# Kernel tuning notes

Measured on AMD Instinct MI355X. Metric: run time of the kernel, lower is better.

The kernel has to match this reference:

```python
"""One inference step (1 layer) of a hybrid decoder trunk whose token-mixing width is split into
two parallel head groups (Hymba-style): an mLSTM matrix-memory group (xLSTM) and a gated linear
attention group (GLA). Both groups read the same RMSNorm-ed input through ONE combined input
projection and are merged by ONE output projection. The channel mixer is a squared-ReLU MLP,
followed by a Gemma-3n style gated per-layer input embedding, and a final RMSNorm.

Inputs
  x_prompt (BATCH, SEQ, D_MODEL), x_sample (DEC_BATCH, DEC_SEQ, D_MODEL)
  p_prompt (DEPTH, BATCH, SEQ, D_PLE), p_sample (DEPTH, DEC_BATCH, DEC_SEQ, D_PLE)
  state_mlstm_C (DEPTH, DEC_BATCH, M_HEADS, M_DH, M_DH)   stabilised matrix memory C~ = C*exp(-m), layout [dk, dv]
  state_mlstm_n (DEPTH, DEC_BATCH, M_HEADS, M_DH)         stabilised normaliser n~
  state_mlstm_m (DEPTH, DEC_BATCH, M_HEADS)               running-max stabiliser m
  state_conv    (DEPTH, DEC_BATCH, CONV_W-1, 2*M_WIDTH)   last pre-conv mLSTM q/k rows
  state_gla_S   (DEPTH, DEC_BATCH, G_HEADS, G_DK, G_DV)   GLA matrix state
  weights (leading DEPTH axis except g_final)

Output tuple
  (y_prompt (BATCH, SEQ, D_MODEL), y_sample (DEC_BATCH, DEC_SEQ, D_MODEL),
   new_C_prompt (DEPTH, BATCH, M_HEADS, M_DH, M_DH), new_n_prompt (DEPTH, BATCH, M_HEADS, M_DH),
   new_m_prompt (DEPTH, BATCH, M_HEADS), new_conv_prompt (DEPTH, BATCH, CONV_W-1, 2*M_WIDTH),
   new_S_prompt (DEPTH, BATCH, G_HEADS, G_DK, G_DV),
   new_C_sample, new_n_sample, new_m_sample, new_conv_sample, new_S_sample  (same with DEC_BATCH))
"""
import math
import jax, jax.numpy as jnp
from jax import lax
import numpy as np

D_MODEL = 1024
BATCH = 8
SEQ = 2048
DEPTH = 1
DEC_BATCH = 128
DEC_SEQ = 1

M_HEADS = 4
M_DH = 128
M_WIDTH = M_HEADS * M_DH
G_HEADS = 4
G_DK = 64
G_DV = 128
G_KW = G_HEADS * G_DK
G_VW = G_HEADS * G_DV
G_RANK = 16
G_TAU = 16.0
MIX_WIDTH = M_WIDTH + G_VW
CONV_W = 4
QK_CONV = 2 * M_WIDTH
D_FF = 4 * D_MODEL
D_PLE = 256
CHUNK = 64
EPS = 1e-6
F_BIAS = 3.0
IN_SIZES = (QK_CONV, M_WIDTH, M_WIDTH, M_HEADS, M_HEADS, G_KW, G_KW, G_VW, G_VW, G_RANK)
D_IN = sum(IN_SIZES)


def rmsnorm(x, g):
    xf = x.astype(jnp.float32)
    y = xf * lax.rsqrt(jnp.mean(xf * xf, axis=-1, keepdims=True) + EPS)
    return (y * g.astype(jnp.float32)).astype(x.dtype)


def headnorm(h, g):
    B, T, H, d = h.shape
    y = h * lax.rsqrt(jnp.mean(h * h, axis=-1, keepdims=True) + EPS)
    return y.reshape(B, T, H * d) * g.astype(jnp.float32)


def to_heads(a, H):
    B, T, _ = a.shape
    return a.reshape(B, T, H, -1).transpose(0, 2, 1, 3).astype(jnp.float32)


def causal_conv(x, buf, w, b):
    T = x.shape[1]
    xpad = jnp.concatenate([buf.astype(x.dtype), x], axis=1)
    y = b
    for j in range(CONV_W):
        y = y + xpad[:, j:j + T] * w[j]
    return jax.nn.silu(y), xpad[:, -(CONV_W - 1):]


def split_chunks(a, nc, L):
    return jnp.moveaxis(a.reshape(a.shape[:2] + (nc, L) + a.shape[3:]), 2, 0)


def mlstm_chunked(q, k, v, ig, lf, C0, n0, m0):
    """Chunkwise-parallel stabilised mLSTM, exact w.r.t. the per-token recurrence
    C_t = f_t C_{t-1} + exp(i_t) k_t v_t^T, n_t = f_t n_{t-1} + exp(i_t) k_t,
    m_t = max(log f_t + m_{t-1}, i_t), h_t = C_t^T q_t / max(|n_t.q_t|, 1).
    q,k,v: (B,H,T,d); ig, lf: (B,H,T); C0 (B,H,d,d), n0 (B,H,d), m0 (B,H)."""
    B, H, T, d = q.shape
    L = math.gcd(T, CHUNK)
    nc = T // L
    causal = jnp.tril(jnp.ones((L, L), dtype=bool))

    def step(carry, inp):
        C, n, m = carry
        qc, kc, vc, ic, fc = inp
        b = jnp.cumsum(fc, axis=-1)
        D = jnp.where(causal, b[..., :, None] - b[..., None, :] + ic[..., None, :], -jnp.inf)
        inter = b + m[..., None]
        m_out = jnp.maximum(inter, jnp.max(D, axis=-1))
        s = jnp.einsum('bhtd,bhsd->bhts', qc, kc) * jnp.exp(D - m_out[..., None])
        scale = jnp.exp(inter - m_out)
        num = scale[..., None] * jnp.einsum('bhtd,bhde->bhte', qc, C) + jnp.einsum('bhts,bhse->bhte', s, vc)
        den = scale * jnp.einsum('bhtd,bhd->bht', qc, n) + jnp.sum(s, axis=-1)
        h = num / jnp.maximum(jnp.abs(den), jnp.exp(-m_out))[..., None]
        bL = b[..., -1]
        dec = bL[..., None] - b + ic
        m_new = jnp.maximum(bL + m, jnp.max(dec, axis=-1))
        wk = jnp.exp(dec - m_new[..., None])
        cs = jnp.exp(bL + m - m_new)
        C_new = cs[..., None, None] * C + jnp.einsum('bhs,bhsd,bhse->bhde', wk, kc, vc)
        n_new = cs[..., None] * n + jnp.einsum('bhs,bhsd->bhd', wk, kc)
        return (C_new, n_new, m_new), h

    xs = (split_chunks(q, nc, L), split_chunks(k, nc, L), split_chunks(v, nc, L),
          split_chunks(ig, nc, L), split_chunks(lf, nc, L))
    (C, n, m), hs = lax.scan(step, (C0, n0, m0), xs)
    h = jnp.moveaxis(hs, 0, 2).reshape(B, H, T, v.shape[-1])
    return h, C, n, m


def gla_chunked(q, k, v, la, S0):
    """Chunkwise gated linear attention, exact w.r.t. S_t = diag(alpha_t) S_{t-1} + k_t v_t^T,
    o_t = S_t^T q_t. q,k,la: (B,H,T,dk); v: (B,H,T,dv); S0: (B,H,dk,dv)."""
    B, H, T, dk = q.shape
    L = math.gcd(T, CHUNK)
    nc = T // L
    causal = jnp.tril(jnp.ones((L, L), dtype=bool))

    def step(S, inp):
        qc, kc, vc, lc = inp
        bc = jnp.cumsum(lc, axis=-2)
        rel = jnp.where(causal[..., None], bc[..., :, None, :] - bc[..., None, :, :], -jnp.inf)
        A = jnp.einsum('bhtd,bhsd,bhtsd->bhts', qc, kc, jnp.exp(rel))
        o = jnp.einsum('bhtd,bhde->bhte', qc * jnp.exp(bc), S) + jnp.einsum('bhts,bhse->bhte', A, vc)
        bL = bc[..., -1:, :]
        S_new = jnp.exp(bL[..., 0, :])[..., None] * S + jnp.einsum('bhsd,bhse->bhde', kc * jnp.exp(bL - bc), vc)
        return S_new, o

    xs = (split_chunks(q, nc, L), split_chunks(k, nc, L), split_chunks(v, nc, L), split_chunks(la, nc, L))
    S, os_ = lax.scan(step, S0, xs)
    o = jnp.moveaxis(os_, 0, 2).reshape(B, H, T, v.shape[-1])
    return o, S


def hybrid_mixer(h, buf, C0, n0, m0, S0, w_in, conv_w, conv_b, b_gate, w_a2, b_a, g_mhead, g_ghead, w_out):
    B, T, _ = h.shape
    proj = h @ w_in
    splits = [int(s) for s in np.cumsum(IN_SIZES)[:-1]]
    qk_raw, mv, mo, mi, mf, gq, gk, gv, gr, ga = jnp.split(proj, splits, axis=-1)
    qk, new_buf = causal_conv(qk_raw, buf, conv_w, conv_b)
    mq, mk = jnp.split(qk, 2, axis=-1)
    gates = jnp.concatenate([mi, mf], axis=-1).astype(jnp.float32) + b_gate.astype(jnp.float32)
    ig = gates[..., :M_HEADS].transpose(0, 2, 1)
    lf = jax.nn.log_sigmoid(gates[..., M_HEADS:]).transpose(0, 2, 1)
    hm, C, n, m = mlstm_chunked(to_heads(mq, M_HEADS), to_heads(mk, M_HEADS) * (M_DH ** -0.5),
                                to_heads(mv, M_HEADS), ig, lf,
                                C0.astype(jnp.float32), n0.astype(jnp.float32), m0.astype(jnp.float32))
    hm = headnorm(hm.transpose(0, 2, 1, 3), g_mhead) * jax.nn.sigmoid(mo.astype(jnp.float32))
    la = jax.nn.log_sigmoid(ga.astype(jnp.float32) @ w_a2.astype(jnp.float32) + b_a.astype(jnp.float32)) / G_TAU
    hg, S = gla_chunked(to_heads(gq, G_HEADS) * (G_DK ** -0.5), to_heads(gk, G_HEADS), to_heads(gv, G_HEADS),
                        to_heads(la, G_HEADS), S0.astype(jnp.float32))
    hg = headnorm(hg.transpose(0, 2, 1, 3), g_ghead) * jax.nn.silu(gr.astype(jnp.float32))
    out = jnp.concatenate([hm, hg], axis=-1).astype(h.dtype) @ w_out
    return out, new_buf, C, n, m, S


def layer(x, p, buf, C0, n0, m0, S0, w_in, conv_w, conv_b, b_gate, w_a2, b_a, g_mhead, g_ghead, w_out,
          g_mix, g_mlp, w1, w2, g_ple, w_ple, w_pg):
    a, new_buf, C, n, m, S = hybrid_mixer(rmsnorm(x, g_mix), buf, C0, n0, m0, S0, w_in, conv_w, conv_b,
                                          b_gate, w_a2, b_a, g_mhead, g_ghead, w_out)
    x = x + a
    u = rmsnorm(x, g_mlp) @ w1
    x = x + jnp.square(jax.nn.relu(u)) @ w2
    x = x + (p @ w_ple) * jax.nn.sigmoid(rmsnorm(x, g_ple) @ w_pg)
    return x, new_buf, C, n, m, S


def setup_inputs(seed: int = 0) -> dict:
    key = jax.random.key(seed)
    ks = jax.random.split(key, 32)
    f32 = jnp.float32
    nrm = lambda k, shape, s=1.0: (jax.random.normal(k, shape, f32) * s)
    Dp = DEPTH
    b_gate = jnp.concatenate([nrm(ks[0], (Dp, M_HEADS), 0.1),
                              F_BIAS + nrm(ks[1], (Dp, M_HEADS), 0.1)], axis=-1)
    return {
        "x_prompt": nrm(ks[2], (BATCH, SEQ, D_MODEL)),
        "x_sample": nrm(ks[3], (DEC_BATCH, DEC_SEQ, D_MODEL)),
        "p_prompt": nrm(ks[4], (Dp, BATCH, SEQ, D_PLE)),
        "p_sample": nrm(ks[5], (Dp, DEC_BATCH, DEC_SEQ, D_PLE)),
        "state_mlstm_C": nrm(ks[6], (Dp, DEC_BATCH, M_HEADS, M_DH, M_DH), 0.05),
        "state_mlstm_n": nrm(ks[7], (Dp, DEC_BATCH, M_HEADS, M_DH), 0.1),
        "state_mlstm_m": nrm(ks[8], (Dp, DEC_BATCH, M_HEADS)),
        "state_conv": nrm(ks[9], (Dp, DEC_BATCH, CONV_W - 1, QK_CONV)),
        "state_gla_S": nrm(ks[10], (Dp, DEC_BATCH, G_HEADS, G_DK, G_DV), 0.1),
        "w_in": nrm(ks[11], (Dp, D_MODEL, D_IN), D_MODEL ** -0.5),
        "conv_w": nrm(ks[12], (Dp, CONV_W, QK_CONV), CONV_W ** -0.5),
        "conv_b": nrm(ks[13], (Dp, QK_CONV), 0.02),
        "b_gate": b_gate,
        "w_a2": nrm(ks[14], (Dp, G_RANK, G_KW), G_RANK ** -0.5),
        "b_a": nrm(ks[15], (Dp, G_KW), 0.1),
        "g_mhead": 1.0 + nrm(ks[16], (Dp, M_WIDTH), 0.02),
        "g_ghead": 1.0 + nrm(ks[17], (Dp, G_VW), 0.02),
        "w_out": nrm(ks[18], (Dp, MIX_WIDTH, D_MODEL), MIX_WIDTH ** -0.5),
        "g_mix": 1.0 + nrm(ks[19], (Dp, D_MODEL), 0.02),
        "g_mlp": 1.0 + nrm(ks[20], (Dp, D_MODEL), 0.02),
        "w1": nrm(ks[21], (Dp, D_MODEL, D_FF), D_MODEL ** -0.5),
        "w2": nrm(ks[22], (Dp, D_FF, D_MODEL), D_FF ** -0.5),
        "g_ple": 1.0 + nrm(ks[23], (Dp, D_MODEL), 0.02),
        "w_ple": nrm(ks[24], (Dp, D_PLE, D_MODEL), D_PLE ** -0.5),
        "w_pg": nrm(ks[25], (Dp, D_MODEL, D_MODEL), D_MODEL ** -0.5),
        "g_final": 1.0 + nrm(ks[26], (D_MODEL,), 0.02),
    }


def reference(x_prompt, x_sample, p_prompt, p_sample, state_mlstm_C, state_mlstm_n, state_mlstm_m,
              state_conv, state_gla_S, w_in, conv_w, conv_b, b_gate, w_a2, b_a, g_mhead, g_ghead, w_out,
              g_mix, g_mlp, w1, w2, g_ple, w_ple, w_pg, g_final):
    Bp = x_prompt.shape[0]
    f32 = jnp.float32
    xp, xs = x_prompt, x_sample
    new_p = ([], [], [], [], [])
    new_s = ([], [], [], [], [])
    for i in range(DEPTH):
        w = (w_in[i], conv_w[i], conv_b[i], b_gate[i], w_a2[i], b_a[i], g_mhead[i], g_ghead[i], w_out[i],
             g_mix[i], g_mlp[i], w1[i], w2[i], g_ple[i], w_ple[i], w_pg[i])
        xp, bp, Cp, np_, mp, Sp = layer(xp, p_prompt[i],
                                        jnp.zeros((Bp, CONV_W - 1, QK_CONV), x_prompt.dtype),
                                        jnp.zeros((Bp, M_HEADS, M_DH, M_DH), f32),
                                        jnp.zeros((Bp, M_HEADS, M_DH), f32),
                                        jnp.zeros((Bp, M_HEADS), f32),
                                        jnp.zeros((Bp, G_HEADS, G_DK, G_DV), f32), *w)
        xs, bs, Cs, ns, ms, Ss = layer(xs, p_sample[i], state_conv[i], state_mlstm_C[i], state_mlstm_n[i],
                                       state_mlstm_m[i], state_gla_S[i], *w)
        for lst, val in zip(new_p, (bp, Cp, np_, mp, Sp)):
            lst.append(val)
        for lst, val in zip(new_s, (bs, Cs, ns, ms, Ss)):
            lst.append(val)
    y_prompt = rmsnorm(xp, g_final)
    y_sample = rmsnorm(xs, g_final)
    conv_p, C_p, n_p, m_p, S_p = [jnp.stack(l, axis=0) for l in new_p]
    conv_s, C_s, n_s, m_s, S_s = [jnp.stack(l, axis=0) for l in new_s]
    return (y_prompt, y_sample, C_p, n_p, m_p, conv_p, S_p, C_s, n_s, m_s, conv_s, S_s)
```

## Files before the change

kernel.hip:

```cpp
#include <hip/hip_runtime.h>
#include <cstdio>
#include <cstdint>


namespace pg8 {
#define PG8_LAS __attribute__((address_space(3)))
typedef unsigned short bf16_t;
typedef short bf16x8 __attribute__((ext_vector_type(8)));
typedef float f32x4 __attribute__((ext_vector_type(4)));
typedef unsigned u32x4 __attribute__((ext_vector_type(4)));
constexpr int BM = 256, BK = 64, HALF = 128, HTB = HALF * BK * 2, STAGE_BYTES = 8 * HTB, NXCD = 8, WGM = 4, MP = 16384;

__host__ __device__ __forceinline__ int lds_byte(int r, int c) { const int st = (r >> 4) * 2 + (c >> 5), rr = r & 15, cc = c & 31, ob = rr * 64 + cc * 2; return st * 1024 + (ob ^ (((ob >> 9) & 1) << 5)); }
__host__ __device__ __forceinline__ void stage_rc(int b, int& R, int& C) { const int st = b / 1024, sb = b % 1024, swz = sb ^ (((sb >> 9) & 1) << 5); R = (st >> 1) * 16 + swz / 64; C = (st & 1) * 32 + (swz % 64) / 2; }
__host__ __device__ __forceinline__ int perm32(int rho) { const int n = rho >> 4, i = rho & 15; return 8 * (i >> 2) + 4 * n + (i & 3); }

struct Unit { int pm, pn; };
struct Gemm { const bf16_t* A; const bf16_t* Bt; int M, N, K; };

struct StaticOrder {
    int nM, nN, nwg, G, c;
    __host__ __device__ void init(int M, int N, int G_, int c_) { nM = M / BM; nN = N / BM; nwg = nM * nN; G = G_; c = c_; }
    __host__ __device__ bool next(int i, Unit& u) const {
        const long L = (long)i * G + c; if (L >= nwg) return false;
        int wgid = (int)L; { const int q = nwg / NXCD, r = nwg % NXCD, xcd = wgid % NXCD, off = wgid / NXCD; wgid = (xcd < r ? xcd * (q + 1) : r * (q + 1) + (xcd - r) * q) + off; }
        const int nig = WGM * nN, gid = wgid / nig, fm = gid * WGM, gsz = (nM - fm) < WGM ? (nM - fm) : WGM;
        u.pm = fm + ((wgid % nig) % gsz); u.pn = (wgid % nig) / gsz; return true;
    }
    __device__ __forceinline__ void a_ready(const Unit&) const {}
    __device__ __forceinline__ void done(const Unit&) const {}
};

__device__ __forceinline__ unsigned cvt_pk_bf16(float lo, float hi) { unsigned r; asm volatile("v_cvt_pk_bf16_f32 %0, %1, %2" : "=v"(r) : "v"(lo), "v"(hi)); return r; }


template <class Epi, class Sched, bool ALIGN_EPI = false, bool SP2 = false>
__device__ __forceinline__ void gemm_phase(PG8_LAS unsigned char* lds, const Gemm g, const Sched& S, const Epi& E) {
    int tid_ = threadIdx.x; asm volatile("" : "+v"(tid_));
    const int tid = tid_, wid = __builtin_amdgcn_readfirstlane(tid >> 6), lane = tid & 63, wr = wid >> 2, wc = wid & 3, fr = lane & 15, fq = lane >> 4;
    const int K = g.K, nt = K / BK;
    unsigned voffA[2], voffB[2];
#pragma unroll
    for (int i = 0; i < 2; ++i) { int R, C; stage_rc(tid * 16 + i * 8192, R, C); const int Rb = Epi::PERM ? ((R & ~31) + perm32(R & 31)) : R;
        voffA[i] = (unsigned)(R * K + C) * 2u; voffB[i] = (unsigned)(Rb * K + C) * 2u; }
    const size_t kstep = (size_t)(BK * 2);
    const size_t hstep = (size_t)HALF * K * 2;
    const size_t tstep = 2 * hstep;
    const unsigned ldsw = (unsigned)wid * 1024u;
    const int aoff = lds_byte(wr * 64 + fr, fq * 8), boff = lds_byte(wc * 32 + fr, fq * 8);
#define PG8_SA(b, h) (((b) * 2 + (h)) * HTB)
#define PG8_SB(b, h) ((4 + (b) * 2 + (h)) * HTB)
#define PG8_STAGE(bufoff, gbase, voff) do { _Pragma("unroll") for (int _i = 0; _i < 2; ++_i) \
        __builtin_amdgcn_global_load_lds((const unsigned*)((const char*)(gbase) + (voff)[_i]), (PG8_LAS unsigned*)(lds + (bufoff) + ldsw + _i * 8192), 16, 0, 0); } while (0)
#define PG8_LDA(dst, b, h) do { _Pragma("unroll") for (int m = 0; m < 4; ++m) _Pragma("unroll") for (int k = 0; k < 2; ++k) dst[m][k] = *(const PG8_LAS bf16x8*)(lds + PG8_SA(b, h) + aoff + m * 2048 + k * 1024); } while (0)
#define PG8_LDB(dst, b, h) do { _Pragma("unroll") for (int n = 0; n < 2; ++n) _Pragma("unroll") for (int k = 0; k < 2; ++k) dst[n][k] = *(const PG8_LAS bf16x8*)(lds + PG8_SB(b, h) + boff + n * 2048 + k * 1024); } while (0)
#define PG8_MMA(ai, bj, At, Bt) do { __builtin_amdgcn_s_setprio(1); _Pragma("unroll") for (int m = 0; m < 4; ++m) _Pragma("unroll") for (int n = 0; n < 2; ++n) _Pragma("unroll") for (int k = 0; k < 2; ++k) \
        acc[ai][bj][m][n] = __builtin_amdgcn_mfma_f32_16x16x32_bf16(Bt[n][k], At[m][k], acc[ai][bj][m][n], 0, 0, 0); __builtin_amdgcn_s_setprio(0); } while (0)
#define PG8_WAIT_V(n) asm volatile("s_waitcnt vmcnt(" #n ")" ::: "memory")
#define PG8_WAIT_L(n) asm volatile("s_waitcnt lgkmcnt(" #n ")" ::: "memory")
#define PG8_BAR __builtin_amdgcn_s_barrier()
#define PG8_SCHED __builtin_amdgcn_sched_barrier(0)
    Unit cur, nxt; int ui = 0;
    if (!S.next(0, cur)) return;
    f32x4 acc[2][2][4][2];
#pragma unroll
    for (int a = 0; a < 2; ++a)
#pragma unroll
        for (int b = 0; b < 2; ++b)
#pragma unroll
            for (int m = 0; m < 4; ++m)
#pragma unroll
                for (int n = 0; n < 2; ++n) acc[a][b][m][n] = (f32x4){0.f, 0.f, 0.f, 0.f};
    bf16x8 At[4][2], B0[2][2], B1[2][2];
    const char* cA = (const char*)g.A + (size_t)cur.pm * tstep; const char* cB = (const char*)g.Bt + (size_t)cur.pn * tstep;
    S.a_ready(cur);
    if constexpr (SP2) {
        PG8_STAGE(PG8_SB(0, 0), cB, voffB); PG8_STAGE(PG8_SB(0, 1), cB + hstep, voffB); PG8_STAGE(PG8_SA(0, 0), cA, voffA); PG8_STAGE(PG8_SA(0, 1), cA + hstep, voffA);
        if (wr == 1) PG8_BAR;
        PG8_WAIT_V(2); PG8_BAR;
        PG8_STAGE(PG8_SB(1, 0), cB + kstep, voffB); PG8_STAGE(PG8_SA(1, 0), cA + kstep, voffA); PG8_STAGE(PG8_SB(1, 1), cB + hstep + kstep, voffB);
        PG8_WAIT_V(6); PG8_BAR;
    } else {
        PG8_STAGE(PG8_SB(0, 0), cB, voffB); PG8_STAGE(PG8_SA(0, 0), cA, voffA); PG8_STAGE(PG8_SB(0, 1), cB + hstep, voffB); PG8_STAGE(PG8_SA(0, 1), cA + hstep, voffA);
        if (wr == 1) PG8_BAR;
        PG8_WAIT_V(4); PG8_BAR;
        PG8_STAGE(PG8_SB(1, 0), cB + kstep, voffB); PG8_STAGE(PG8_SA(1, 0), cA + kstep, voffA); PG8_STAGE(PG8_SB(1, 1), cB + hstep + kstep, voffB);
        PG8_WAIT_V(6); PG8_BAR;
    }
    for (;;) {
        const bool has_next = S.next(ui + 1, nxt);
        const char* nA = has_next ? (const char*)g.A + (size_t)nxt.pm * tstep : cA; const char* nB = has_next ? (const char*)g.Bt + (size_t)nxt.pn * tstep : cB;
        for (int t = 0; t < nt; t += 2) {
            const bool last = (t == nt - 2);
            const char* a1 = cA + (size_t)(t + 1) * kstep;
            const char* a2 = last ? nA : cA + (size_t)(t + 2) * kstep; const char* b2 = last ? nB : cB + (size_t)(t + 2) * kstep;
            const char* a3 = a2 + kstep; const char* b3 = b2 + kstep;
            if (last && has_next) S.a_ready(nxt);
            const bool fullm = cur.pm < MP / BM;
            if constexpr (SP2) {
            PG8_LDB(B0, 0, 0); PG8_LDB(B1, 0, 1); PG8_SCHED; PG8_LDA(At, 0, 0); PG8_STAGE(PG8_SA(1, 1), a1 + hstep, voffA);
            PG8_WAIT_V(8); PG8_WAIT_L(0); PG8_BAR; PG8_MMA(0, 0, At, B0); PG8_MMA(0, 1, At, B1); PG8_BAR; PG8_SCHED;
            PG8_LDA(At, 0, 1); PG8_STAGE(PG8_SB(0, 0), b2, voffB); PG8_STAGE(PG8_SB(0, 1), b2 + hstep, voffB); PG8_STAGE(PG8_SA(0, 0), a2, voffA);
            PG8_WAIT_V(8); PG8_WAIT_L(0); PG8_BAR; if (fullm) { PG8_MMA(1, 0, At, B0); PG8_MMA(1, 1, At, B1); } PG8_BAR; PG8_SCHED;
            PG8_LDB(B0, 1, 0); PG8_LDB(B1, 1, 1); PG8_SCHED; PG8_LDA(At, 1, 0); PG8_STAGE(PG8_SA(0, 1), a2 + hstep, voffA);
            PG8_WAIT_V(8); PG8_WAIT_L(0); PG8_BAR; PG8_MMA(0, 0, At, B0); PG8_MMA(0, 1, At, B1); PG8_BAR; PG8_SCHED;
            PG8_LDA(At, 1, 1); PG8_STAGE(PG8_SB(1, 0), b3, voffB); PG8_STAGE(PG8_SB(1, 1), b3 + hstep, voffB); PG8_STAGE(PG8_SA(1, 0), a3, voffA);
            PG8_WAIT_V(8); PG8_WAIT_L(0); PG8_BAR; if (fullm) { PG8_MMA(1, 0, At, B0); PG8_MMA(1, 1, At, B1); } PG8_BAR; PG8_SCHED;
            } else {
            PG8_LDB(B0, 0, 0); PG8_SCHED; PG8_LDA(At, 0, 0); PG8_STAGE(PG8_SA(1, 1), a1 + hstep, voffA);
            PG8_WAIT_L(8); PG8_BAR; PG8_WAIT_L(0); PG8_MMA(0, 0, At, B0); PG8_BAR; PG8_SCHED;
            PG8_LDB(B1, 0, 1); PG8_STAGE(PG8_SB(0, 0), b2, voffB);
            PG8_BAR; PG8_WAIT_L(0); PG8_MMA(0, 1, At, B1); PG8_BAR;
            PG8_LDA(At, 0, 1); PG8_STAGE(PG8_SA(0, 0), a2, voffA);
            PG8_BAR; PG8_WAIT_L(0); PG8_MMA(1, 0, At, B0); PG8_BAR; PG8_SCHED;
            PG8_STAGE(PG8_SB(0, 1), b2 + hstep, voffB);
            PG8_WAIT_V(6); PG8_BAR; PG8_MMA(1, 1, At, B1); PG8_BAR;
            PG8_LDB(B0, 1, 0); PG8_SCHED; PG8_LDA(At, 1, 0); PG8_STAGE(PG8_SA(0, 1), a2 + hstep, voffA);
            PG8_WAIT_L(8); PG8_BAR; PG8_WAIT_L(0); PG8_MMA(0, 0, At, B0); PG8_BAR; PG8_SCHED;
            PG8_LDB(B1, 1, 1); PG8_STAGE(PG8_SB(1, 0), b3, voffB);
            PG8_BAR; PG8_WAIT_L(0); PG8_MMA(0, 1, At, B1); PG8_BAR;
            PG8_LDA(At, 1, 1); PG8_STAGE(PG8_SA(1, 0), a3, voffA);
            PG8_BAR; PG8_WAIT_L(0); PG8_MMA(1, 0, At, B0); PG8_BAR; PG8_SCHED;
            PG8_STAGE(PG8_SB(1, 1), b3 + hstep, voffB);
            PG8_WAIT_V(6); PG8_BAR; PG8_MMA(1, 1, At, B1); PG8_BAR;
            }
        }
        if constexpr (ALIGN_EPI) { if (wr == 0) PG8_BAR; }
        if constexpr (!Epi::AFTER_DRAIN) { E(acc, cur, wr, wc, fr, fq); S.done(cur); }
        if (!has_next) break;
#pragma unroll
        for (int a = 0; a < 2; ++a)
#pragma unroll
            for (int b = 0; b < 2; ++b)
#pragma unroll
                for (int m = 0; m < 4; ++m)
#pragma unroll
                    for (int n = 0; n < 2; ++n) acc[a][b][m][n] = (f32x4){0.f, 0.f, 0.f, 0.f};
        cur = nxt; cA = nA; cB = nB; ++ui;
        if constexpr (ALIGN_EPI) { if (wr == 1) PG8_BAR; }
    }
    PG8_WAIT_V(0);
    if constexpr (!ALIGN_EPI) { if (wr == 0) PG8_BAR; }
    PG8_BAR;
    if constexpr (Epi::AFTER_DRAIN) { E.fused(acc, cur, wr, wc, fr, fq, lds, wid, lane); S.done(cur); }
#undef PG8_SA
#undef PG8_SB
#undef PG8_STAGE
#undef PG8_LDA
#undef PG8_LDB
#undef PG8_MMA
#undef PG8_WAIT_V
#undef PG8_WAIT_L
#undef PG8_BAR
#undef PG8_SCHED
}
}

#ifndef PG8_SP2
#define PG8_SP2 true
#endif
#ifndef PG8_ALIGN
#define PG8_ALIGN true
#endif

constexpr int NWAVES = 8;
constexpr int D = 1024, SEQ = 2048, NB = 8, MP = NB * SEQ  , MSMP = 128  , MV = MP + MSMP  , MR = 16640  ;
constexpr int FF = 4096, DPLE = 256, NCH = SEQ / 64  ;
constexpr int PS = 3840;
constexpr int C_MQ = 0, C_MK = 512, C_MV = 1024, C_MO = 1536, C_GQ = 2048, C_GK = 2304, C_GV = 2560, C_GR = 3072, C_SM = 3584;
constexpr float EPS = 1e-6f;
constexpr size_t O_YP = 0, O_YS = 16777216, O_CP = 16908288, O_NP = 17432576, O_MP = 17436672, O_CVP = 17436704, O_SP = 17461280,
                 O_CS = 17723424, O_NS = 26112032, O_MS = 26177568, O_CVS = 26178080, O_SS = 26571296;
constexpr size_t MiB = 1u << 20;
constexpr size_t WS_CTL = 0, CTL_ZERO_BYTES = 1 * MiB;
constexpr size_t CTL_BAR_B = 16384, CTL_SS1_B = 262144, CTL_SS2_B = 393216, CTL_SS3_B = 524288;
constexpr size_t WS_WIN = 1 * MiB, WS_WOUT = 9 * MiB, WS_W1 = 11 * MiB, WS_W2 = 19 * MiB, WS_WPG = 27 * MiB, WS_WPLE = 29 * MiB;
constexpr size_t WS_PB = 30 * MiB, WS_NC = 39 * MiB, WS_MC = WS_NC + 512 * 1024, WS_R1 = 40 * MiB, WS_R2 = 73 * MiB, WS_CSM = 195 * MiB, WS_CSG = 227 * MiB;
constexpr size_t WS_X1B = WS_R2, WS_U = 106 * MiB, WS_PP = 106 * MiB, WS_END = 247 * MiB;
static_assert(WS_R2 + (size_t)MR * PS * 2 <= WS_CSM && WS_R1 + (size_t)MR * D * 2 <= WS_R2 && WS_U + (size_t)MR * FF * 2 <= WS_END && WS_X1B + (size_t)MR * D * 2 <= WS_U && WS_PB + (size_t)MR * DPLE * 2 <= WS_NC, "ws map");
constexpr size_t SC_QP = 0, SC_KW = (size_t)MP * 512, SC_QG = (size_t)MP * 1024, SC_KG = (size_t)MP * 1280;
static_assert((SC_KG + (size_t)MP * 256) * 2 <= (size_t)MP * D * 4, "P2 scratch inside y_prompt");
constexpr size_t WS_GA = 244 * MiB, WS_GB = WS_GA + 256 * 1024, WS_EBL = WS_GB + 256 * 1024, WS_PMX = WS_EBL + 256 * 1024, WS_BLS = WS_PMX + 4096;
constexpr int LDS_BYTES = 147456, MISC_OFF = LDS_BYTES - 256;

#define GAS __attribute__((address_space(1)))
#define LAS __attribute__((address_space(3)))
typedef unsigned short bf16;
typedef unsigned v4u __attribute__((ext_vector_type(4)));
typedef unsigned v2u __attribute__((ext_vector_type(2)));
typedef float f32x4 __attribute__((ext_vector_type(4)));
typedef short bf16x8 __attribute__((ext_vector_type(8)));
typedef GAS unsigned gu32;
#define RLX_AGENT __ATOMIC_RELAXED, __HIP_MEMORY_SCOPE_AGENT
#define LDS_WAIT() asm volatile("s_waitcnt lgkmcnt(0)" ::: "memory")
#define VM_WAIT() asm volatile("s_waitcnt vmcnt(0)" ::: "memory")
#define LBAR() do { asm volatile("s_waitcnt lgkmcnt(0)" ::: "memory"); __builtin_amdgcn_s_barrier(); asm volatile("" ::: "memory"); } while (0)
__device__ __forceinline__ unsigned f2bf(float f) { unsigned u = __builtin_bit_cast(unsigned, f); return (u + 0x7fffu + ((u >> 16) & 1u)) >> 16; }
__device__ __forceinline__ unsigned pk2(float lo, float hi) { unsigned r; asm volatile("v_cvt_pk_bf16_f32 %0, %1, %2" : "=v"(r) : "v"(lo), "v"(hi)); return r; }
__device__ __forceinline__ float bf2f(unsigned b) { return __builtin_bit_cast(float, b << 16); }
__device__ __forceinline__ float bflo(unsigned w) { return __builtin_bit_cast(float, w << 16); }
__device__ __forceinline__ float bfhi(unsigned w) { return __builtin_bit_cast(float, w & 0xffff0000u); }
__device__ __forceinline__ float logsig(float x) { return fminf(x, 0.f) - __logf(1.f + __expf(-fabsf(x))); }
__device__ __forceinline__ float sigmoidf(float x) { return __builtin_amdgcn_rcpf(1.f + __expf(-x)); }
__device__ __forceinline__ float rsqrt_fast(float x) { return __builtin_amdgcn_rsqf(x); }

#define XB_TMO      128
#define XB_XCNT(j)  (256  + 64 * (j))
#define XB_XSUB(j)  (1280 + 64 * (j))
#define XB_XGEN(j)  (2304 + 64 * (j))
#define XB_TOP      3328
#define XB_TOPGEN   3392
#define XCD_BAR_WORDS 3456
#define XB_SPIN_CAP (1u << 22)
__device__ __forceinline__ unsigned xb_ld(unsigned* p)              { return __hip_atomic_load(p, __ATOMIC_RELAXED, __HIP_MEMORY_SCOPE_AGENT); }
__device__ __forceinline__ unsigned xb_add(unsigned* p, unsigned v) { return __hip_atomic_fetch_add(p, v, __ATOMIC_RELAXED, __HIP_MEMORY_SCOPE_AGENT); }
__device__ __forceinline__ unsigned xb_xcc_id() { return (unsigned)__builtin_amdgcn_s_getreg((3 << 11) | 20) & 0xFu; }
#define XB_SPIN(cond, bar) do { unsigned _sp = 0; while (cond) { __builtin_amdgcn_s_sleep(1); \
    if ((++_sp & 255u) == 0u) { if (xb_ld(&(bar)[XB_TMO])) break; if (_sp > XB_SPIN_CAP) { atomicAdd(&(bar)[XB_TMO], 1u); break; } } } } while (0)
struct XcdBarrier { unsigned* bar; unsigned x; volatile LAS unsigned* st; };
__device__ __forceinline__ XcdBarrier xcd_barrier_post(unsigned* bar, volatile LAS unsigned* st) {
    XcdBarrier b; b.bar = bar; b.x = xb_xcc_id(); b.st = st;
    if (threadIdx.x == 0) (void)xb_add(&bar[XB_XCNT(b.x)], 1u);
    return b;
}
__device__ __forceinline__ void xcd_barrier_complete(unsigned* bar, unsigned x, unsigned& nloc, unsigned& nx) {
    const unsigned G = gridDim.x * gridDim.y * gridDim.z;
    unsigned sum, cnt, mine, sp = 0u;
    for (;;) {
        sum = 0u; cnt = 0u; mine = 0u;
#pragma unroll
        for (unsigned j = 0; j < 16; ++j) { const unsigned c = xb_ld(&bar[XB_XCNT(j)]); sum += c; cnt += (c > 0u) ? 1u : 0u; mine = (j == x) ? c : mine; }
        if (sum == G) break;
        __builtin_amdgcn_s_sleep(1);
        if ((++sp & 255u) == 0u) { if (xb_ld(&bar[XB_TMO])) break; if (sp > XB_SPIN_CAP) { atomicAdd(&bar[XB_TMO], 1u); break; } }
    }
    nloc = mine > 0u ? mine : 1u; nx = cnt > 0u ? cnt : 1u;
}
__device__ __forceinline__ void xcd_barrier(const XcdBarrier& b) {
    asm volatile("s_waitcnt vmcnt(0)" ::: "memory");
    __syncthreads();
    if (threadIdx.x == 0) {
        unsigned* bar = b.bar;
        __builtin_amdgcn_s_waitcnt(0);
        unsigned nloc = b.st[0], nx = b.st[1];
        if (nloc == 0u) { xcd_barrier_complete(bar, b.x, nloc, nx); b.st[0] = nloc; b.st[1] = nx; }
        const unsigned old = xb_add(&bar[XB_XSUB(b.x)], 1u);
        const unsigned gen = old / nloc;
        if (old + 1u == (gen + 1u) * nloc) {
            __builtin_amdgcn_fence(__ATOMIC_RELEASE, "agent");
            asm volatile("s_waitcnt vmcnt(0)" ::: "memory");
            const unsigned og = xb_add(&bar[XB_TOP], 1u);
            const unsigned tg = og / nx;
            if (og + 1u == (tg + 1u) * nx) xb_add(&bar[XB_TOPGEN], 1u);
            else XB_SPIN(xb_ld(&bar[XB_TOPGEN]) == tg, bar);
            __builtin_amdgcn_fence(__ATOMIC_ACQUIRE, "agent");
            xb_add(&bar[XB_XGEN(b.x)], 1u);
            asm volatile("s_waitcnt vmcnt(0)" ::: "memory");
        } else {
            XB_SPIN(xb_ld(&bar[XB_XGEN(b.x)]) == gen, bar);
            __builtin_amdgcn_fence(__ATOMIC_ACQUIRE, "agent");
            asm volatile("s_waitcnt vmcnt(0)" ::: "memory");
        }
    }
    __syncthreads();
}

struct Args { const float* in[26]; float* out; unsigned char* ws; int ph_lo, ph_hi, li, pad; };
typedef const Args __attribute__((address_space(4))) CArgs;
struct Frame {
    LAS unsigned char* lds;
    char* ldsg;
    int G;
    CArgs* a;
};
#define F_TID ((int)threadIdx.x)
#define F_LANE ((int)(threadIdx.x & 63))
#define F_WAVE (__builtin_amdgcn_readfirstlane((int)(threadIdx.x >> 6)))
#define IN_F(k) (F.a->in[k])
#define X_P IN_F(0)
#define X_S IN_F(1)
#define P_P IN_F(2)
#define P_S IN_F(3)
#define ST_C IN_F(4)
#define ST_N IN_F(5)
#define ST_M IN_F(6)
#define ST_CONV IN_F(7)
#define ST_S IN_F(8)
#define W_IN IN_F(9)
#define CONV_W IN_F(10)
#define CONV_B IN_F(11)
#define B_GATE CONSTF(IN_F(12))
#define W_A2 CONSTF(IN_F(13))
#define B_A CONSTF(IN_F(14))
#define G_MHEAD IN_F(15)
#define G_GHEAD IN_F(16)
#define W_OUT IN_F(17)
#define G_MIX IN_F(18)
#define G_MLP IN_F(19)
#define W1 IN_F(20)
#define W2 IN_F(21)
#define G_PLE IN_F(22)
#define W_PLE IN_F(23)
#define W_PG IN_F(24)
#define G_FINAL IN_F(25)
typedef const float __attribute__((address_space(4))) cfloat;
#define CONSTF(p) ((cfloat*)(unsigned long long)(p))
#define OUTP (F.a->out)
#define WSB (F.a->ws)
#define WIN_T ((bf16*)(WSB + WS_WIN))
#define WOUT_T ((bf16*)(WSB + WS_WOUT))
#define W1_T ((bf16*)(WSB + WS_W1))
#define W2_T ((bf16*)(WSB + WS_W2))
#define WPG_T ((bf16*)(WSB + WS_WPG))
#define WPLE_T ((bf16*)(WSB + WS_WPLE))
#define PBUF ((bf16*)(WSB + WS_PB))
#define R1B ((bf16*)(WSB + WS_R1))
#define PROJ ((bf16*)(WSB + WS_R2))
#define X1B ((bf16*)(WSB + WS_X1B))
#define UBUF ((bf16*)(WSB + WS_U))
#define CSM ((bf16*)(WSB + WS_CSM))
#define CSG ((bf16*)(WSB + WS_CSG))
#define NCS ((float*)(WSB + WS_NC))
#define MCS ((float*)(WSB + WS_MC))
#define SS1 ((float*)(WSB + CTL_SS1_B))
#define SS2 ((float*)(WSB + CTL_SS2_B))
#define SS3 ((float*)(WSB + CTL_SS3_B))
#define PPB ((bf16*)(WSB + WS_PP))
#define GA_A ((float*)(WSB + WS_GA))
#define GA_B ((float*)(WSB + WS_GB))
#define EBLG ((float*)(WSB + WS_EBL))
#define PMXG ((float*)(WSB + WS_PMX))
#define BLSG ((float*)(WSB + WS_BLS))
#define SCR ((bf16*)OUTP)

__device__ __forceinline__ float wave_sum(float v) {
#pragma unroll
    for (int o = 1; o < 64; o <<= 1) v += __shfl_xor(v, o);
    return v;
}
__device__ __forceinline__ float wave_max(float v) {
#pragma unroll
    for (int o = 1; o < 64; o <<= 1) v = fmaxf(v, __shfl_xor(v, o));
    return v;
}
template <int CTRL, int ROWMASK> __device__ __forceinline__ float dpp_f(float idv, float v) {
    return __builtin_bit_cast(float, __builtin_amdgcn_update_dpp(__builtin_bit_cast(int, idv), __builtin_bit_cast(int, v), CTRL, ROWMASK, 0xf, false));
}
__device__ __forceinline__ float wave_scan_sum(float v, int) {
    v += dpp_f<0x111, 0xf>(0.f, v); v += dpp_f<0x112, 0xf>(0.f, v); v += dpp_f<0x114, 0xf>(0.f, v); v += dpp_f<0x118, 0xf>(0.f, v);
    v += dpp_f<0x142, 0xa>(0.f, v); v += dpp_f<0x143, 0xc>(0.f, v);
    return v;
}
__device__ __forceinline__ float wave_scan_max(float v, int) {
    const float ninf = -__builtin_inff();
    v = fmaxf(v, dpp_f<0x111, 0xf>(ninf, v)); v = fmaxf(v, dpp_f<0x112, 0xf>(ninf, v)); v = fmaxf(v, dpp_f<0x114, 0xf>(ninf, v)); v = fmaxf(v, dpp_f<0x118, 0xf>(ninf, v));
    v = fmaxf(v, dpp_f<0x142, 0xa>(ninf, v)); v = fmaxf(v, dpp_f<0x143, 0xc>(ninf, v));
    return v;
}

__device__ __forceinline__ int win_src_col(int np) {
    if (np < 2048) return np;
    if (np < 3584) return np + 8;
    const int j = np - 3584;
    if (j < 8) return 2048 + j;
    if (j < 24) return 3592 + (j - 8);
    return -1;
}
template <int MODE>
__device__ __forceinline__ void p0_transpose_item(const float* W, int K, int N, bf16* WT, const float* gain, LAS float* scr, int item, int nblk, int lane) {
    const int kb = item / nblk, nb = item % nblk, k0 = 64 * kb, n0 = 32 * nb;
    if (MODE == 1 && n0 >= 3584) {
        const int src = win_src_col(n0 + (lane & 31));
#pragma unroll 8
        for (int i = 0; i < 32; ++i) { const int kk = 2 * i + (lane >> 5); float v = 0.f; if (src >= 0) v = W[(size_t)(k0 + kk) * N + src] * gain[k0 + kk]; scr[kk * 33 + (lane & 31)] = v; }
    } else {
        const int s0 = (MODE == 1 && n0 >= 2048) ? n0 + 8 : n0; const float cs = (MODE == 1 && n0 >= C_GQ && n0 < C_GK) ? 0.125f : 1.f;
        const int n4 = lane & 7, kq = lane >> 3;
        f32x4 v[8];
#pragma unroll
        for (int i = 0; i < 8; ++i) v[i] = *(const f32x4*)(W + (size_t)(k0 + kq + 8 * i) * N + s0 + 4 * n4);
#pragma unroll
        for (int i = 0; i < 8; ++i) { const int kk = kq + 8 * i; const float gsc = gain ? gain[k0 + kk] * cs : cs; LAS float* d = scr + kk * 33 + 4 * n4;
            d[0] = v[i][0] * gsc; d[1] = v[i][1] * gsc; d[2] = v[i][2] * gsc; d[3] = v[i][3] * gsc; }
    }
    LDS_WAIT(); asm volatile("" ::: "memory");
    const int c = lane & 7;
#pragma unroll
    for (int j = 0; j < 4; ++j) { const int n = (lane >> 3) + 8 * j; const LAS float* s = scr + (8 * c) * 33 + n;
        v4u o; o.x = pk2(s[0 * 33], s[1 * 33]); o.y = pk2(s[2 * 33], s[3 * 33]); o.z = pk2(s[4 * 33], s[5 * 33]); o.w = pk2(s[6 * 33], s[7 * 33]);
        *(GAS v4u*)(WT + (size_t)(n0 + n) * K + k0 + 8 * c) = o; }
    LDS_WAIT(); asm volatile("" ::: "memory");
}
__device__ __forceinline__ void p0_prologue(Frame& F) {
    LAS float* scr = (LAS float*)(F.lds + F_WAVE * 16384);
    const int gw = blockIdx.x * NWAVES + F_WAVE, NGW = F.G * NWAVES, lane = F_LANE;
    for (int m0 = gw; m0 < MV; m0 += 4 * NGW) {
        f32x4 v[4][4]; f32x4 pv[4];
#pragma unroll
        for (int q = 0; q < 4; ++q) { const int m = m0 + q * NGW; if (m < MV) {
            const float* xrow = m < MP ? X_P + (size_t)m * D : X_S + (size_t)(m - MP) * D; const float* prow = m < MP ? P_P + (size_t)m * DPLE : P_S + (size_t)(m - MP) * DPLE;
#pragma unroll
            for (int j = 0; j < 4; ++j) v[q][j] = __builtin_nontemporal_load((const GAS f32x4*)xrow + lane + 64 * j);
            pv[q] = __builtin_nontemporal_load((const GAS f32x4*)prow + lane); } }
#pragma unroll
        for (int q = 0; q < 4; ++q) { const int m = m0 + q * NGW; if (m < MV) {
            float s = 0.f;
#pragma unroll
            for (int j = 0; j < 4; ++j) s += (v[q][j].x * v[q][j].x + v[q][j].y * v[q][j].y) + (v[q][j].z * v[q][j].z + v[q][j].w * v[q][j].w);
            const float r = rsqrt_fast(wave_sum(s) * (1.f / D) + EPS);
            GAS unsigned long long* o8 = (GAS unsigned long long*)(R1B + (size_t)m * D) + lane;
#pragma unroll
            for (int j = 0; j < 4; ++j) o8[64 * j] = (unsigned long long)pk2(v[q][j].x * r, v[q][j].y * r) | ((unsigned long long)pk2(v[q][j].z * r, v[q][j].w * r) << 32);
            ((GAS unsigned long long*)(PBUF + (size_t)m * DPLE))[lane] = (unsigned long long)pk2(pv[q].x, pv[q].y) | ((unsigned long long)pk2(pv[q].z, pv[q].w) << 32); } }
    }
    constexpr int NB_IN = PS / 32, I_IN = (D / 64) * NB_IN;
    for (int it = gw; it < I_IN; it += NGW) p0_transpose_item<1>(W_IN, D, 3608, WIN_T, G_MIX, scr, it, NB_IN, lane);
}
__device__ __forceinline__ void late_weight_copies(Frame& F, int wg, int nwg) {
    LAS float* scr = (LAS float*)(F.lds + F_WAVE * 16384);
    const int gw = wg * NWAVES + F_WAVE, NGW = nwg * NWAVES, lane = F_LANE;
    constexpr int NB_D = D / 32, NB_FF = FF / 32;
    constexpr int I_OUT = (D / 64) * NB_D, I_1 = (D / 64) * NB_FF, I_2 = (FF / 64) * NB_D, I_PG = I_OUT, I_PLE = (DPLE / 64) * NB_D;
    constexpr int NITEMS = I_OUT + I_1 + I_2 + I_PG + I_PLE;
    for (int it = gw; it < NITEMS; it += NGW) {
        int r = it;
        if (r < I_OUT) { p0_transpose_item<0>(W_OUT, D, D, WOUT_T, nullptr, scr, r, NB_D, lane); continue; } r -= I_OUT;
        if (r < I_1) { p0_transpose_item<0>(W1, D, FF, W1_T, G_MLP, scr, r, NB_FF, lane); continue; } r -= I_1;
        if (r < I_2) { p0_transpose_item<0>(W2, FF, D, W2_T, nullptr, scr, r, NB_D, lane); continue; } r -= I_2;
        if (r < I_PG) { p0_transpose_item<0>(W_PG, D, D, WPG_T, G_PLE, scr, r, NB_D, lane); continue; } r -= I_PG;
        p0_transpose_item<0>(W_PLE, DPLE, D, WPLE_T, nullptr, scr, r, NB_D, lane);
    }
}

struct EpiProj {
    static constexpr bool PERM = true, AFTER_DRAIN = false;
    bf16* O; int ldc;
    __device__ __forceinline__ void operator()(const f32x4 (&acc)[2][2][4][2], const pg8::Unit& u, int wr, int wc, int fr, int fq) const {
        const int row0 = u.pm * 256 + wr * 64 + fr, col0 = u.pn * 256 + wc * 32 + 8 * fq;
#pragma unroll
        for (int ai = 0; ai < 2; ++ai)
#pragma unroll
            for (int m = 0; m < 4; ++m) { bf16* rowp = O + (size_t)(row0 + ai * 128 + m * 16) * ldc + col0;
#pragma unroll
                for (int bj = 0; bj < 2; ++bj) { const f32x4 v0 = acc[ai][bj][m][0], v1 = acc[ai][bj][m][1];
                    v4u w; w.x = pg8::cvt_pk_bf16(v0[0], v0[1]); w.y = pg8::cvt_pk_bf16(v0[2], v0[3]); w.z = pg8::cvt_pk_bf16(v1[0], v1[1]); w.w = pg8::cvt_pk_bf16(v1[2], v1[3]);
                    *(v4u*)(rowp + bj * 128) = w; } }
    }
};
template <bool RES_BF16> struct EpiRes {
    static constexpr bool PERM = true, AFTER_DRAIN = false;
    const void* res; bf16* ob; float* ss; const float* rsq;
    __device__ __forceinline__ void operator()(const f32x4 (&acc)[2][2][4][2], const pg8::Unit& u, int wr, int wc, int fr, int fq) const {
        const int row0 = u.pm * 256 + wr * 64 + fr, col0 = u.pn * 256 + wc * 32 + 8 * fq;
#pragma unroll
        for (int ai = 0; ai < 2; ++ai)
#pragma unroll
            for (int m = 0; m < 4; ++m) { const int row = row0 + ai * 128 + m * 16;
                const size_t off = (size_t)row * D + col0;
                float s = 0.f, q = 1.f;
                if constexpr (RES_BF16) q = __builtin_amdgcn_rcpf(rsq[row] * (1.f / D) + EPS);
#pragma unroll
                for (int bj = 0; bj < 2; ++bj) {
                    f32x4 r0, r1;
                    if constexpr (RES_BF16) { const v4u rw = *(const v4u*)((const bf16*)res + off + bj * 128);
                        r0 = (f32x4){bflo(rw.x), bfhi(rw.x), bflo(rw.y), bfhi(rw.y)}; r1 = (f32x4){bflo(rw.z), bfhi(rw.z), bflo(rw.w), bfhi(rw.w)}; }
                    else { r0 = *(const f32x4*)((const float*)res + off + bj * 128); r1 = *(const f32x4*)((const float*)res + off + bj * 128 + 4); }
                    const f32x4 v0 = RES_BF16 ? acc[ai][bj][m][0] * q + r0 : acc[ai][bj][m][0] + r0, v1 = RES_BF16 ? acc[ai][bj][m][1] * q + r1 : acc[ai][bj][m][1] + r1;
                    v4u w; w.x = pg8::cvt_pk_bf16(v0[0], v0[1]); w.y = pg8::cvt_pk_bf16(v0[2], v0[3]); w.z = pg8::cvt_pk_bf16(v1[0], v1[1]); w.w = pg8::cvt_pk_bf16(v1[2], v1[3]);
                    *(v4u*)(ob + off + bj * 128) = w;
                    s += (v0[0] * v0[0] + v0[1] * v0[1]) + (v0[2] * v0[2] + v0[3] * v0[3]) + (v1[0] * v1[0] + v1[1] * v1[1]) + (v1[2] * v1[2] + v1[3] * v1[3]);
                }
                s += __shfl_xor(s, 16); s += __shfl_xor(s, 32);
                if (fq == 0) atomicAdd(ss + row, s);
                asm volatile("" ::: "memory"); }
    }
};
struct EpiU {
    static constexpr bool PERM = true, AFTER_DRAIN = false;
    bf16* O;
    __device__ __forceinline__ void operator()(const f32x4 (&acc)[2][2][4][2], const pg8::Unit& u, int wr, int wc, int fr, int fq) const {
        const int row0 = u.pm * 256 + wr * 64 + fr, col0 = u.pn * 256 + wc * 32 + 8 * fq;
#pragma unroll
        for (int ai = 0; ai < 2; ++ai)
#pragma unroll
            for (int m = 0; m < 4; ++m) { const int row = row0 + ai * 128 + m * 16;
                bf16* rowp = O + (size_t)row * FF + col0;
#pragma unroll
                for (int bj = 0; bj < 2; ++bj) { f32x4 v0 = acc[ai][bj][m][0], v1 = acc[ai][bj][m][1];
#pragma unroll
                    for (int j = 0; j < 4; ++j) { v0[j] = fmaxf(v0[j], 0.f); v1[j] = fmaxf(v1[j], 0.f); }
                    v0 = v0 * v0; v1 = v1 * v1;
                    v4u w; w.x = pg8::cvt_pk_bf16(v0[0], v0[1]); w.y = pg8::cvt_pk_bf16(v0[2], v0[3]); w.z = pg8::cvt_pk_bf16(v1[0], v1[1]); w.w = pg8::cvt_pk_bf16(v1[2], v1[3]);
                    *(v4u*)(rowp + bj * 128) = w; } }
    }
};
struct EpiPle {
    static constexpr bool PERM = true, AFTER_DRAIN = false;
    const bf16* x2b; const bf16* Pp; bf16* x3b; const float* ss2; float* ss3;
    __device__ __forceinline__ void operator()(const f32x4 (&acc)[2][2][4][2], const pg8::Unit& u, int wr, int wc, int fr, int fq) const {
        const int row0 = u.pm * 256 + wr * 64 + fr, col0 = u.pn * 256 + wc * 32 + 8 * fq;
#pragma unroll
        for (int ai = 0; ai < 2; ++ai)
#pragma unroll
            for (int m = 0; m < 4; ++m) { const int row = row0 + ai * 128 + m * 16;
                const float r = rsqrt_fast(ss2[row] * (1.f / D) + EPS);
                float s = 0.f;
#pragma unroll
                for (int bj = 0; bj < 2; ++bj) {
                    const size_t off = (size_t)row * D + col0 + bj * 128;
                    const v4u pw = *(const v4u*)(Pp + off), xw = *(const v4u*)(x2b + off);
                    unsigned o[4];
#pragma unroll
                    for (int n = 0; n < 2; ++n) {
                        const float p0[4] = {bflo(pw[2 * n]), bfhi(pw[2 * n]), bflo(pw[2 * n + 1]), bfhi(pw[2 * n + 1])};
                        const float x0[4] = {bflo(xw[2 * n]), bfhi(xw[2 * n]), bflo(xw[2 * n + 1]), bfhi(xw[2 * n + 1])};
                        float v0[4];
#pragma unroll
                        for (int j = 0; j < 4; ++j) v0[j] = x0[j] + p0[j] * sigmoidf(acc[ai][bj][m][n][j] * r);
                        o[2 * n] = pg8::cvt_pk_bf16(v0[0], v0[1]); o[2 * n + 1] = pg8::cvt_pk_bf16(v0[2], v0[3]);
                        s += (v0[0] * v0[0] + v0[1] * v0[1]) + (v0[2] * v0[2] + v0[3] * v0[3]);
                    }
                    *(v4u*)(x3b + off) = (v4u){o[0], o[1], o[2], o[3]};
                    asm volatile("" ::: "memory");
                }
                s += __shfl_xor(s, 16); s += __shfl_xor(s, 32);
                if (fq == 0) atomicAdd(ss3 + row, s);
                asm volatile("" ::: "memory"); }
    }
};

constexpr size_t CTL_PCNT_B = 655360, WS_XBUF = 246 * MiB;
struct EpiPleFinal {
    static constexpr bool PERM = true, AFTER_DRAIN = true;
    const bf16* x2b; const bf16* Pp; float* y; const float* ss2; const float* gfin; float* xbuf; unsigned* cnt;
    __device__ __forceinline__ void fused(f32x4 (&acc)[2][2][4][2], const pg8::Unit& u, int wr, int wc, int fr, int fq, LAS unsigned char* lds, int wid, int lane) const {
        LAS float* Pt = (LAS float*)lds;
        LAS float* St = (LAS float*)(lds + 4096);
        const int lrow0 = wr * 64 + fr, col0 = u.pn * 256 + wc * 32 + 8 * fq;
#pragma unroll
        for (int ai = 0; ai < 2; ++ai)
#pragma unroll
            for (int m = 0; m < 4; ++m) { const int lrow = lrow0 + ai * 128 + m * 16, row = u.pm * 256 + lrow;
                const float r = rsqrt_fast(ss2[row] * (1.f / D) + EPS);
                float s = 0.f;
#pragma unroll
                for (int bj = 0; bj < 2; ++bj) {
                    const size_t off = (size_t)row * D + col0 + bj * 128;
                    const v4u pw = *(const v4u*)(Pp + off), xw = *(const v4u*)(x2b + off);
#pragma unroll
                    for (int n = 0; n < 2; ++n) {
                        const float p0[4] = {bflo(pw[2 * n]), bfhi(pw[2 * n]), bflo(pw[2 * n + 1]), bfhi(pw[2 * n + 1])};
                        const float x0[4] = {bflo(xw[2 * n]), bfhi(xw[2 * n]), bflo(xw[2 * n + 1]), bfhi(xw[2 * n + 1])};
#pragma unroll
                        for (int j = 0; j < 4; ++j) { const float v = x0[j] + p0[j] * sigmoidf(acc[ai][bj][m][n][j] * r); acc[ai][bj][m][n][j] = v; s += v * v; }
                    }
                    asm volatile("" ::: "memory");
                }
                s += __shfl_xor(s, 16); s += __shfl_xor(s, 32);
                if (fq == 0) Pt[lrow * 4 + wc] = s; }
        asm volatile("s_waitcnt lgkmcnt(0)" ::: "memory"); __builtin_amdgcn_s_barrier(); asm volatile("" ::: "memory");
        const int prow = wid * 32 + (lane & 31);
        if (lane < 32) { const f32x4 p4 = *(const LAS f32x4*)(Pt + prow * 4);
            __hip_atomic_store(xbuf + ((size_t)u.pm * 256 + prow) * 4 + u.pn, (p4[0] + p4[1]) + (p4[2] + p4[3]), __ATOMIC_RELAXED, __HIP_MEMORY_SCOPE_AGENT); }
        asm volatile("s_waitcnt vmcnt(0)" ::: "memory");
        if (lane == 0) __hip_atomic_fetch_add(cnt + 64 * u.pm, 1u, __ATOMIC_RELAXED, __HIP_MEMORY_SCOPE_AGENT);
        if (wid == 0) {
            unsigned sp = 0;
            while ((unsigned)__builtin_amdgcn_readfirstlane(__hip_atomic_load(cnt + 64 * u.pm, __ATOMIC_RELAXED, __HIP_MEMORY_SCOPE_AGENT)) < 32u) { __builtin_amdgcn_s_sleep(2); if (++sp > (1u << 22)) break; }
            __builtin_amdgcn_fence(__ATOMIC_ACQUIRE, "agent");
        }
        asm volatile("s_waitcnt vmcnt(0) lgkmcnt(0)" ::: "memory"); __builtin_amdgcn_s_barrier(); asm volatile("" ::: "memory");
        if (lane < 32) { const float* sl = xbuf + ((size_t)u.pm * 256 + prow) * 4; float t = 0.f;
#pragma unroll
            for (int q = 0; q < 4; ++q) t += __hip_atomic_load(sl + q, __ATOMIC_RELAXED, __HIP_MEMORY_SCOPE_AGENT);
            St[prow] = rsqrt_fast(t * (1.f / D) + EPS); }
        asm volatile("s_waitcnt lgkmcnt(0)" ::: "memory"); __builtin_amdgcn_s_barrier(); asm volatile("" ::: "memory");
        f32x4 gf[2][2];
#pragma unroll
        for (int bj = 0; bj < 2; ++bj)
#pragma unroll
            for (int n = 0; n < 2; ++n) gf[bj][n] = *(const f32x4*)(gfin + col0 + bj * 128 + 4 * n);
#pragma unroll
        for (int ai = 0; ai < 2; ++ai)
#pragma unroll
            for (int m = 0; m < 4; ++m) { const int lrow = lrow0 + ai * 128 + m * 16; const float rs = St[lrow];
                float* yp = y + (size_t)(u.pm * 256 + lrow) * D + col0;
#pragma unroll
                for (int bj = 0; bj < 2; ++bj)
#pragma unroll
                    for (int n = 0; n < 2; ++n) *(f32x4*)(yp + bj * 128 + 4 * n) = acc[ai][bj][m][n] * rs * gf[bj][n]; }
        asm volatile("s_waitcnt lgkmcnt(0)" ::: "memory"); __builtin_amdgcn_s_barrier(); asm volatile("" ::: "memory");
    }
};

__device__ __forceinline__ f32x4 mfma16(bf16x8 a, bf16x8 b, f32x4 c) { return __builtin_amdgcn_mfma_f32_16x16x32_bf16(a, b, c, 0, 0, 0); }
__device__ __forceinline__ bf16x8 lds_frag(const char* p) { return *(const bf16x8*)p; }
constexpr int TS = 144;
constexpr int QS_P = 272;
constexpr float KSCALE = 0.08838834764831845f;

__device__ __forceinline__ void p2p_item(Frame& F, int b, int c) {
    float* WKL = (float*)F.ldsg;
    const int tid = F_TID, lane = F_LANE, w = F_WAVE;
    const size_t row0 = (size_t)b * SEQ + c * 64;
    const bf16* P = PROJ;
    if (w < 4) { const int h = w, bh = b * 4 + h; const size_t row = row0 + lane;
        const float ig = bf2f(P[row * PS + C_SM + h]) + B_GATE[h], lf = logsig(bf2f(P[row * PS + C_SM + 4 + h]) + B_GATE[4 + h]);
        const float bc = wave_scan_sum(lf, lane), a = ig - bc; const float pmax = wave_max(a);
        GA_A[(size_t)bh * SEQ + c * 64 + lane] = a; GA_B[(size_t)bh * SEQ + c * 64 + lane] = bc;
        if (lane == 63) { PMXG[bh * NCH + c] = pmax; BLSG[bh * NCH + c] = bc; }
        WKL[h * 64 + lane] = __expf(a - pmax) * KSCALE; }
    {
      constexpr int GP = 528;
      char* QL = F.ldsg + 1024; char* KL = QL + 64 * GP;
#pragma unroll
      for (int i = 0; i < 4; ++i) { const int pc = tid + 512 * i, r_ = pc >> 5, c16 = pc & 31;
          *(v4u*)(QL + r_ * GP + 16 * c16) = *(const v4u*)(P + (row0 + r_) * PS + C_GQ + 8 * c16); *(v4u*)(KL + r_ * GP + 16 * c16) = *(const v4u*)(P + (row0 + r_) * PS + C_GK + 8 * c16); }
      const int hg = w >> 1, d0 = 32 * (w & 1), bh = b * 4 + hg, colb = hg * 64 + d0; const size_t row = row0 + lane;
      const v4u ga0 = *(const v4u*)(P + row * PS + C_SM + 8), ga1 = *(const v4u*)(P + row * PS + C_SM + 16);
      float ga[16];
#pragma unroll
      for (int i = 0; i < 4; ++i) { ga[2 * i] = bflo(ga0[i]); ga[2 * i + 1] = bfhi(ga0[i]); ga[8 + 2 * i] = bflo(ga1[i]); ga[8 + 2 * i + 1] = bfhi(ga1[i]); }
      cfloat* wa = W_A2 + colb; cfloat* ba = B_A + colb; float* ebl = EBLG + (size_t)(bh * NCH + c) * 64 + d0;
      unsigned* myq = (unsigned*)(QL + lane * GP + 2 * colb); unsigned* myk = (unsigned*)(KL + lane * GP + 2 * colb);
      LBAR();
#pragma unroll 1
      for (int j = 0; j < 16; ++j) {
          float z0 = ba[2 * j], z1 = ba[2 * j + 1];
#pragma unroll
          for (int q = 0; q < 16; ++q) { z0 += ga[q] * wa[q * 256 + 2 * j]; z1 += ga[q] * wa[q * 256 + 2 * j + 1]; }
          const float b0 = wave_scan_sum(logsig(z0) * (1.f / 16.f), lane), b1 = wave_scan_sum(logsig(z1) * (1.f / 16.f), lane);
          if (lane == 63) { ebl[2 * j] = __expf(b0); ebl[2 * j + 1] = __expf(b1); }
          const unsigned qw = myq[j], kw = myk[j];
          myq[j] = pk2(bflo(qw) * __expf(b0), bfhi(qw) * __expf(b1)); myk[j] = pk2(bflo(kw) * __expf(-b0), bfhi(kw) * __expf(-b1));
      }
      LBAR();
#pragma unroll
      for (int i = 0; i < 4; ++i) { const int pc = tid + 512 * i, r_ = pc >> 5, c16 = pc & 31;
          *(v4u*)(SCR + SC_QG + (row0 + r_) * 256 + 8 * c16) = *(const v4u*)(QL + r_ * GP + 16 * c16); *(v4u*)(SCR + SC_KG + (row0 + r_) * 256 + 8 * c16) = *(const v4u*)(KL + r_ * GP + 16 * c16); } }
    {
      const int isk = tid >> 8, pc = tid & 255, h = pc >> 6, ch = isk * 512 + 2 * pc;
      float cw[4][2], cb[2];
#pragma unroll
      for (int j = 0; j < 4; ++j) { cw[j][0] = CONV_W[j * 1024 + ch]; cw[j][1] = CONV_W[j * 1024 + ch + 1]; }
      cb[0] = CONV_B[ch]; cb[1] = CONV_B[ch + 1];
      const bf16* src = P + row0 * PS + (isk ? C_MK : C_MQ) + 2 * pc;
      bf16* dst = SCR + (isk ? SC_KW : SC_QP) + row0 * 512 + 2 * pc;
      unsigned cur[19], nxt[16];
#pragma unroll
      for (int i = 0; i < 3; ++i) cur[i] = (c > 0) ? *(const unsigned*)(src + (long)(i - 3) * PS) : 0u;
#pragma unroll
      for (int i = 0; i < 16; ++i) nxt[i] = *(const unsigned*)(src + (long)i * PS);
#pragma unroll 1
      for (int gq = 0; gq < 4; ++gq) {
#pragma unroll
          for (int i = 0; i < 16; ++i) cur[3 + i] = nxt[i];
          if (gq < 3) {
#pragma unroll
              for (int i = 0; i < 16; ++i) nxt[i] = *(const unsigned*)(src + (long)(16 * (gq + 1) + i) * PS);
          }
#pragma unroll
          for (int i = 0; i < 16; ++i) { float a0 = cb[0], a1 = cb[1];
#pragma unroll
              for (int j = 0; j < 4; ++j) { a0 += cw[j][0] * bflo(cur[i + j]); a1 += cw[j][1] * bfhi(cur[i + j]); }
              a0 = a0 * sigmoidf(a0); a1 = a1 * sigmoidf(a1);
              if (isk) { const float wk = WKL[h * 64 + 16 * gq + i]; a0 *= wk; a1 *= wk; }
              *(unsigned*)(dst + (size_t)(16 * gq + i) * 512) = pk2(a0, a1); }
#pragma unroll
          for (int i = 0; i < 3; ++i) cur[i] = cur[16 + i];
      } }
    LBAR();
}

constexpr int NCI = 2;
__device__ __forceinline__ void chain_mlstm(Frame& F, int b, int h, int sl) {
    char* L = F.ldsg;
    constexpr int KT_B = 64 * TS, VT_B = 128 * TS, NP_B = 16 * 64 * 4, BUF_B = KT_B + VT_B + NP_B;
    float* PM = (float*)(L + NCI * BUF_B); float* BLs = PM + 32; float* MCc = BLs + 32; float* CSs = MCc + 40; float* E2s = CSs + 32;
    const int tid = F_TID, lane = F_LANE, w = F_WAVE, r = lane & 15, g = lane >> 4;
    const int bh = b * 4 + h; const size_t rowb = (size_t)b * SEQ;
    if (tid < 32) { PM[tid] = PMXG[bh * NCH + tid]; BLs[tid] = BLSG[bh * NCH + tid]; }
    __syncthreads();
    if (tid == 0) { float m = 0.f; for (int c = 0; c < NCH; ++c) { const float M = fmaxf(m, PM[c]); MCc[c] = m; CSs[c] = __expf(m - M); E2s[c] = __expf(PM[c] - M); m = BLs[c] + M; } MCc[32] = m; }
    __syncthreads();
    const int dpk = tid & 31, tg = tid >> 5, dpv = tid & 63, sg = tid >> 6;
    const int dt = w & 3, eb = 4 * (w >> 2);
    f32x4 acc[4];
#pragma unroll
    for (int i = 0; i < 4; ++i) acc[i] = (f32x4){0.f, 0.f, 0.f, 0.f};
    float nst = 0.f;
    unsigned krq[NCI][4], vrq[NCI][8];
    const bf16* kbase = SCR + SC_KW + (rowb + 4 * tg) * 512 + h * 128 + 64 * sl + 2 * dpk; const bf16* vbase = PROJ + (rowb + 8 * sg) * PS + C_MV + h * 128 + 2 * dpv;
#pragma unroll
    for (int q = 0; q < NCI; ++q) {
#pragma unroll
        for (int i = 0; i < 4; ++i) krq[q][i] = *(const unsigned*)(kbase + (size_t)(64 * q + i) * 512);
#pragma unroll
        for (int i = 0; i < 8; ++i) vrq[q][i] = *(const unsigned*)(vbase + (size_t)(64 * q + i) * PS);
    }
    for (int c0 = 0; c0 < NCH; c0 += NCI) {
#pragma unroll
        for (int q = 0; q < NCI; ++q) { char* KT = L + q * BUF_B; char* VT = KT + KT_B; float* NP = (float*)(VT + VT_B);
            const unsigned* kr = krq[q]; const unsigned* vr = vrq[q];
            *(v2u*)(KT + (2 * dpk) * TS + 8 * tg) = (v2u){(kr[0] & 0xffffu) | (kr[1] << 16), (kr[2] & 0xffffu) | (kr[3] << 16)};
            *(v2u*)(KT + (2 * dpk + 1) * TS + 8 * tg) = (v2u){(kr[0] >> 16) | (kr[1] & 0xffff0000u), (kr[2] >> 16) | (kr[3] & 0xffff0000u)};
            NP[tg * 64 + 2 * dpk] = (bflo(kr[0]) + bflo(kr[1])) + (bflo(kr[2]) + bflo(kr[3])); NP[tg * 64 + 2 * dpk + 1] = (bfhi(kr[0]) + bfhi(kr[1])) + (bfhi(kr[2]) + bfhi(kr[3]));
            unsigned v0p[4], v1p[4];
#pragma unroll
            for (int i = 0; i < 8; i += 2) { v0p[i >> 1] = (vr[i] & 0xffffu) | (vr[i + 1] << 16); v1p[i >> 1] = (vr[i] >> 16) | (vr[i + 1] & 0xffff0000u); }
            *(v4u*)(VT + (2 * dpv) * TS + 16 * sg) = (v4u){v0p[0], v0p[1], v0p[2], v0p[3]};
            *(v4u*)(VT + (2 * dpv + 1) * TS + 16 * sg) = (v4u){v1p[0], v1p[1], v1p[2], v1p[3]}; }
        if (c0 + NCI < NCH) {
#pragma unroll
            for (int q = 0; q < NCI; ++q) {
#pragma unroll
                for (int i = 0; i < 4; ++i) krq[q][i] = *(const unsigned*)(kbase + (size_t)(64 * (c0 + NCI + q) + i) * 512);
#pragma unroll
                for (int i = 0; i < 8; ++i) vrq[q][i] = *(const unsigned*)(vbase + (size_t)(64 * (c0 + NCI + q) + i) * PS);
            }
        }
        LBAR();
        f32x4 ta[NCI][4];
#pragma unroll
        for (int q = 0; q < NCI; ++q) { const char* KT = L + q * BUF_B; const char* VT = KT + KT_B;
#pragma unroll
            for (int i = 0; i < 4; ++i) ta[q][i] = (f32x4){0.f, 0.f, 0.f, 0.f};
#pragma unroll
            for (int kk = 0; kk < 2; ++kk) {
                const bf16x8 af = lds_frag(KT + (16 * dt + r) * TS + (32 * kk + 8 * g) * 2);
#pragma unroll
                for (int i = 0; i < 4; ++i) ta[q][i] = mfma16(af, lds_frag(VT + (16 * (eb + i) + r) * TS + (32 * kk + 8 * g) * 2), ta[q][i]);
            } }
#pragma unroll
        for (int q = 0; q < NCI; ++q) { const int c = c0 + q;
            { bf16* cst = CSM + (size_t)(bh * NCH + c) * 16384;
#pragma unroll
              for (int i = 0; i < 4; ++i)
                  *(v2u*)(cst + ((eb + i) * 8 + 4 * sl + dt) * 256 + r * 16 + 4 * g) = (v2u){pg8::cvt_pk_bf16(acc[i][0], acc[i][1]), pg8::cvt_pk_bf16(acc[i][2], acc[i][3])};
              if (tid < 64) NCS[(size_t)(bh * NCH + c) * 128 + 64 * sl + tid] = nst;
              if (tid == 0 && sl == 0) MCS[bh * NCH + c] = MCc[c]; }
            const float cs = CSs[c], e2 = E2s[c];
            if (tid < 64) { const float* NP = (const float*)(L + q * BUF_B + KT_B + VT_B); float s = 0.f;
#pragma unroll
                for (int k = 0; k < 16; ++k) s += NP[k * 64 + tid];
                nst = cs * nst + e2 * s; }
#pragma unroll
            for (int i = 0; i < 4; ++i) acc[i] = acc[i] * cs + ta[q][i] * e2; }
        LBAR();
    }
    { float* Co = OUTP + O_CP + (size_t)bh * 16384;
#pragma unroll
      for (int i = 0; i < 4; ++i)
#pragma unroll
          for (int j = 0; j < 4; ++j) Co[(64 * sl + 16 * dt + 4 * g + j) * 128 + 16 * (eb + i) + r] = acc[i][j];
      if (tid < 64) OUTP[O_NP + (size_t)bh * 128 + 64 * sl + tid] = nst;
      if (tid == 0 && sl == 0) OUTP[O_MP + bh] = MCc[32]; }
    __syncthreads();
}

__device__ __forceinline__ void chain_gla(Frame& F, int b, int hg, int sl) {
    char* L = F.ldsg;
    constexpr int KT_B = 32 * TS, VT_B = 128 * TS, BUF_B = KT_B + VT_B;
    const int tid = F_TID, lane = F_LANE, w = F_WAVE, r = lane & 15, g = lane >> 4;
    const int bh = b * 4 + hg; const size_t rowb = (size_t)b * SEQ;
    const int dpv = tid & 63, sg = tid >> 6;
    const int dt = w & 1, eb = 2 * (w >> 1);
    f32x4 acc[2];
    acc[0] = (f32x4){0.f, 0.f, 0.f, 0.f}; acc[1] = acc[0];
    v2u k4q[NCI]; f32x4 ebq[NCI]; unsigned vrq[NCI][8];
    const bf16* kbase = SCR + SC_KG + (rowb + lane) * 256 + hg * 64 + 32 * sl + 4 * w; const bf16* vbase = PROJ + (rowb + 8 * sg) * PS + C_GV + hg * 128 + 2 * dpv;
    const float* ebase = EBLG + (size_t)bh * NCH * 64 + 32 * sl + 16 * dt + 4 * g;
#pragma unroll
    for (int q = 0; q < NCI; ++q) { k4q[q] = *(const v2u*)(kbase + (size_t)(64 * q) * 256); ebq[q] = *(const f32x4*)(ebase + q * 64);
#pragma unroll
        for (int i = 0; i < 8; ++i) vrq[q][i] = *(const unsigned*)(vbase + (size_t)(64 * q + i) * PS); }
    for (int c0 = 0; c0 < NCH; c0 += NCI) {
        f32x4 eb4[NCI];
#pragma unroll
        for (int q = 0; q < NCI; ++q) { char* KT = L + q * BUF_B; char* VT = KT + KT_B; const v2u k4 = k4q[q]; const unsigned* vr = vrq[q]; eb4[q] = ebq[q];
            *(bf16*)(KT + (4 * w + 0) * TS + 2 * lane) = (bf16)(k4[0] & 0xffffu); *(bf16*)(KT + (4 * w + 1) * TS + 2 * lane) = (bf16)(k4[0] >> 16);
            *(bf16*)(KT + (4 * w + 2) * TS + 2 * lane) = (bf16)(k4[1] & 0xffffu); *(bf16*)(KT + (4 * w + 3) * TS + 2 * lane) = (bf16)(k4[1] >> 16);
            unsigned v0p[4], v1p[4];
#pragma unroll
            for (int i = 0; i < 8; i += 2) { v0p[i >> 1] = (vr[i] & 0xffffu) | (vr[i + 1] << 16); v1p[i >> 1] = (vr[i] >> 16) | (vr[i + 1] & 0xffff0000u); }
            *(v4u*)(VT + (2 * dpv) * TS + 16 * sg) = (v4u){v0p[0], v0p[1], v0p[2], v0p[3]};
            *(v4u*)(VT + (2 * dpv + 1) * TS + 16 * sg) = (v4u){v1p[0], v1p[1], v1p[2], v1p[3]}; }
        if (c0 + NCI < NCH) {
#pragma unroll
            for (int q = 0; q < NCI; ++q) { k4q[q] = *(const v2u*)(kbase + (size_t)(64 * (c0 + NCI + q)) * 256); ebq[q] = *(const f32x4*)(ebase + (c0 + NCI + q) * 64);
#pragma unroll
                for (int i = 0; i < 8; ++i) vrq[q][i] = *(const unsigned*)(vbase + (size_t)(64 * (c0 + NCI + q) + i) * PS); }
        }
        LBAR();
        f32x4 ta[NCI][2];
#pragma unroll
        for (int q = 0; q < NCI; ++q) { const char* KT = L + q * BUF_B; const char* VT = KT + KT_B;
            ta[q][0] = (f32x4){0.f, 0.f, 0.f, 0.f}; ta[q][1] = ta[q][0];
#pragma unroll
            for (int kk = 0; kk < 2; ++kk) {
                const bf16x8 af = lds_frag(KT + (16 * dt + r) * TS + (32 * kk + 8 * g) * 2);
#pragma unroll
                for (int i = 0; i < 2; ++i) ta[q][i] = mfma16(af, lds_frag(VT + (16 * (eb + i) + r) * TS + (32 * kk + 8 * g) * 2), ta[q][i]);
            } }
#pragma unroll
        for (int q = 0; q < NCI; ++q) { const int c = c0 + q;
            bf16* cst = CSG + (size_t)(bh * NCH + c) * 8192;
#pragma unroll
            for (int i = 0; i < 2; ++i)
                *(v2u*)(cst + ((eb + i) * 4 + 2 * sl + dt) * 256 + r * 16 + 4 * g) = (v2u){pg8::cvt_pk_bf16(acc[i][0], acc[i][1]), pg8::cvt_pk_bf16(acc[i][2], acc[i][3])};
            acc[0] = (acc[0] + ta[q][0]) * eb4[q]; acc[1] = (acc[1] + ta[q][1]) * eb4[q]; }
        LBAR();
    }
    { float* So = OUTP + O_SP + (size_t)bh * 8192;
#pragma unroll
      for (int i = 0; i < 2; ++i)
#pragma unroll
          for (int j = 0; j < 4; ++j) So[(32 * sl + 16 * dt + 4 * g + j) * 128 + 16 * (eb + i) + r] = acc[i][j]; }
    __syncthreads();
}

__device__ __forceinline__ void sample_item(Frame& F, int n, int hh, float* Wl, int lane) {
    asm volatile("" : "+v"(lane));
    float* qv = Wl; float* kv = Wl + 128; float* vv = Wl + 256; float* al = Wl + 384;
    const size_t row = (size_t)MP + n;
    const bf16* Pr = PROJ + row * PS;
    const bool gla = hh >= 4; const int h = hh & 3;
    const int e4 = lane & 31, dh = lane >> 5;
    float cs = 1.f, wkk = 1.f, dinv = 1.f;
    if (!gla) {
        float qk2[2][2];
#pragma unroll
        for (int isk = 0; isk < 2; ++isk)
#pragma unroll
            for (int q = 0; q < 2; ++q) { const int d = lane + 64 * q, ch = isk * 512 + h * 128 + d;
                const float* scv = ST_CONV + (size_t)n * 3 * 1024 + ch;
                float a = CONV_B[ch] + CONV_W[ch] * scv[0] + CONV_W[1024 + ch] * scv[1024] + CONV_W[2048 + ch] * scv[2048] + CONV_W[3072 + ch] * bf2f(Pr[(isk ? C_MK : C_MQ) + h * 128 + d]);
                a = a * sigmoidf(a); if (isk) a *= KSCALE; qk2[isk][q] = a; (isk ? kv : qv)[d] = a; }
        vv[lane] = bf2f(Pr[C_MV + h * 128 + lane]); vv[lane + 64] = bf2f(Pr[C_MV + h * 128 + lane + 64]);
        const float* n0 = ST_N + ((size_t)n * 4 + h) * 128; const float n00 = n0[lane], n01 = n0[lane + 64];
        const float qk = wave_sum(qk2[0][0] * qk2[1][0] + qk2[0][1] * qk2[1][1]), qn = wave_sum(qk2[0][0] * n00 + qk2[0][1] * n01);
        const float ig = bf2f(Pr[C_SM + h]) + B_GATE[h], lf = logsig(bf2f(Pr[C_SM + 4 + h]) + B_GATE[4 + h]);
        const float m0 = ST_M[n * 4 + h], mn = fmaxf(lf + m0, ig);
        wkk = __expf(ig - mn); cs = __expf(lf + m0 - mn);
        const float den = cs * qn + qk * wkk;
        dinv = __builtin_amdgcn_rcpf(fmaxf(fabsf(den), __expf(-mn)));
        float* nsO = OUTP + O_NS + ((size_t)n * 4 + h) * 128; nsO[lane] = cs * n00 + wkk * qk2[1][0]; nsO[lane + 64] = cs * n01 + wkk * qk2[1][1];
        if (lane == 0) OUTP[O_MS + n * 4 + h] = mn;
    } else {
        qv[lane] = bf2f(Pr[C_GQ + h * 64 + lane]); kv[lane] = bf2f(Pr[C_GK + h * 64 + lane]);
        vv[lane] = bf2f(Pr[C_GV + h * 128 + lane]); vv[lane + 64] = bf2f(Pr[C_GV + h * 128 + lane + 64]);
        { const int col = h * 64 + lane; float z = B_A[col];
#pragma unroll
          for (int q = 0; q < 16; ++q) z += bf2f(Pr[C_SM + 8 + q]) * IN_F(13)[q * 256 + col];
          al[lane] = __expf(logsig(z) * (1.f / 16.f)); }
    }
    asm volatile("s_waitcnt lgkmcnt(0)" ::: "memory");
    const f32x4 v4 = *(const f32x4*)(vv + 4 * e4);
    f32x4 hp = (f32x4){0.f, 0.f, 0.f, 0.f};
    if (!gla) {
        const float* C0 = ST_C + ((size_t)n * 4 + h) * 16384 + (size_t)(64 * dh) * 128 + 4 * e4; float* Cn = OUTP + O_CS + ((size_t)n * 4 + h) * 16384 + (size_t)(64 * dh) * 128 + 4 * e4;
        for (int i0 = 0; i0 < 64; i0 += 8) { f32x4 c0[8];
#pragma unroll
            for (int i = 0; i < 8; ++i) c0[i] = __builtin_nontemporal_load((const f32x4*)(C0 + (i0 + i) * 128));
#pragma unroll
            for (int i = 0; i < 8; ++i) { const int d = 64 * dh + i0 + i; const f32x4 cn = c0[i] * cs + v4 * (wkk * kv[d]); __builtin_nontemporal_store(cn, (f32x4*)(Cn + (i0 + i) * 128)); hp += cn * qv[d]; } }
    } else {
        const float* S0 = ST_S + ((size_t)n * 4 + h) * 8192 + (size_t)(32 * dh) * 128 + 4 * e4; float* Sn = OUTP + O_SS + ((size_t)n * 4 + h) * 8192 + (size_t)(32 * dh) * 128 + 4 * e4;
        for (int i0 = 0; i0 < 32; i0 += 8) { f32x4 c0[8];
#pragma unroll
            for (int i = 0; i < 8; ++i) c0[i] = __builtin_nontemporal_load((const f32x4*)(S0 + (i0 + i) * 128));
#pragma unroll
            for (int i = 0; i < 8; ++i) { const int d = 32 * dh + i0 + i; const f32x4 sn = c0[i] * al[d] + v4 * kv[d]; __builtin_nontemporal_store(sn, (f32x4*)(Sn + (i0 + i) * 128)); hp += sn * qv[d]; } }
    }
#pragma unroll
    for (int j = 0; j < 4; ++j) hp[j] += __shfl_xor(hp[j], 32);
    hp = hp * dinv;
    float ssum = (hp[0] * hp[0] + hp[1] * hp[1]) + (hp[2] * hp[2] + hp[3] * hp[3]);
#pragma unroll
    for (int o = 1; o < 32; o <<= 1) ssum += __shfl_xor(ssum, o);
    const float rn = rsqrt_fast(ssum * (1.f / 128.f) + EPS);
    if (lane < 32) {
        const v2u gw = *(const v2u*)(Pr + (gla ? C_GR : C_MO) + h * 128 + 4 * e4);
        const f32x4 g4 = *(const f32x4*)((gla ? G_GHEAD : G_MHEAD) + h * 128 + 4 * e4);
        const float gt[4] = {bflo(gw[0]), bfhi(gw[0]), bflo(gw[1]), bfhi(gw[1])}; float o[4];
#pragma unroll
        for (int j = 0; j < 4; ++j) { const float sg_ = sigmoidf(gt[j]); o[j] = hp[j] * rn * g4[j] * (gla ? gt[j] * sg_ : sg_); }
        int e4o = e4; asm volatile("" : "+v"(e4o));
        *(v2u*)(R1B + row * D + (gla ? 512 : 0) + h * 128 + 4 * e4o) = (v2u){pg8::cvt_pk_bf16(o[0], o[1]), pg8::cvt_pk_bf16(o[2], o[3])};
    }
    asm volatile("s_waitcnt lgkmcnt(0)" ::: "memory");
}

constexpr int P2B_QS = 0, P2B_KS = 64 * QS_P, P2B_VT = P2B_KS + 80 * QS_P, P2B_PS = P2B_VT + 128 * TS, P2B_FL = P2B_PS + 64 * TS, P2B_HALF = P2B_FL + 2560;
static_assert(2 * P2B_HALF <= MISC_OFF, "P2b LDS");
__device__ __forceinline__ void p2b_unit(Frame& F, int u, const bool GLA, char* L, int ltid, int lw, int lane) {
    const int v = u & 1023, bh = v >> 5, c = v & 31, b = bh >> 2, h = bh & 3, r = lane & 15, g = lane >> 4;
    const size_t rowb = (size_t)b * SEQ + c * 64;
    const bf16* P = PROJ;
    char* QSp = L + P2B_QS; char* KSp = L + P2B_KS; char* VTp = L + P2B_VT; char* PSp = L + P2B_PS;
    float* af = (float*)(L + P2B_FL); float* Mf = af + 64; float* scf = af + 128; float* enf = af + 192; float* dinvf = af + 256; float* ssq = af + 320;
    const int QP = GLA ? TS : QS_P;
    const int NK = GLA ? 2 : 4;
    bf16x8 cfr[2][4];
    { const bf16* CT = GLA ? CSG + (size_t)(bh * NCH + c) * 8192 : CSM + (size_t)(bh * NCH + c) * 16384;
#pragma unroll
      for (int n2 = 0; n2 < 2; ++n2)
#pragma unroll
          for (int kk = 0; kk < 4; ++kk) if (kk < NK) cfr[n2][kk] = *(const bf16x8*)(CT + ((2 * lw + n2) * (GLA ? 4 : 8) + 2 * kk + (g >> 1)) * 256 + r * 16 + 8 * (g & 1)); }
    const int dp = ltid & 63, sg = ltid >> 6;
    v2u gwq[4][2];
#pragma unroll
    for (int mt = 0; mt < 4; ++mt)
#pragma unroll
        for (int n2 = 0; n2 < 2; ++n2) gwq[mt][n2] = *(const v2u*)(P + (rowb + 16 * mt + r) * PS + (GLA ? C_GR : C_MO) + h * 128 + 32 * lw + 16 * n2 + 4 * g);
    float* rsf = ssq + 256;
    if (!GLA) {
        { const float a = GA_A[(size_t)bh * SEQ + c * 64 + lane], bc = GA_B[(size_t)bh * SEQ + c * 64 + lane];
          const float pm = wave_scan_max(a, lane);
          const float mc = MCS[bh * NCH + c], pmx = PMXG[bh * NCH + c], Mt = fmaxf(mc, pm);
          if (lw == 0) { Mf[lane] = Mt; scf[lane] = __expf(mc - Mt); enf[lane] = __expf(-(bc + Mt)); rsf[lane] = __expf(pmx - Mt); } }
        {
#pragma unroll
          for (int i = 0; i < 4; ++i) { const int pc = ltid + 256 * i, row = pc >> 4, c16 = pc & 15;
              const v4u qq = *(const v4u*)(SCR + SC_QP + (rowb + row) * 512 + h * 128 + 8 * c16), kk4 = *(const v4u*)(SCR + SC_KW + (rowb + row) * 512 + h * 128 + 8 * c16);
              *(v4u*)(QSp + row * QS_P + 16 * c16) = qq; *(v4u*)(KSp + row * QS_P + 16 * c16) = kk4; } }
        if (ltid < 128) *(bf16*)(KSp + 64 * QS_P + 2 * ltid) = (bf16)f2bf(NCS[(size_t)(bh * NCH + c) * 128 + ltid]);
        for (int i = ltid; i < 15 * 64; i += 256) *(unsigned*)(KSp + (65 + i / 64) * QS_P + 4 * (i & 63)) = 0u;
    } else {
#pragma unroll
        for (int i = 0; i < 2; ++i) { const int pc = ltid + 256 * i, row = pc >> 3, c16 = pc & 7;
            const v4u qq = *(const v4u*)(SCR + SC_QG + (rowb + row) * 256 + h * 64 + 8 * c16), kk4 = *(const v4u*)(SCR + SC_KG + (rowb + row) * 256 + h * 64 + 8 * c16);
            *(v4u*)(QSp + row * TS + 16 * c16) = qq; *(v4u*)(KSp + row * TS + 16 * c16) = kk4; }
    }
    {
      unsigned vr[16];
#pragma unroll
      for (int i = 0; i < 16; ++i) vr[i] = *(const unsigned*)(P + (rowb + 16 * sg + i) * PS + (GLA ? C_GV : C_MV) + h * 128 + 2 * dp);
      unsigned v0p[8], v1p[8];
#pragma unroll
      for (int i = 0; i < 16; i += 2) { v0p[i >> 1] = (vr[i] & 0xffffu) | (vr[i + 1] << 16); v1p[i >> 1] = (vr[i] >> 16) | (vr[i + 1] & 0xffff0000u); }
      *(v4u*)(VTp + (2 * dp) * TS + 32 * sg) = (v4u){v0p[0], v0p[1], v0p[2], v0p[3]}; *(v4u*)(VTp + (2 * dp) * TS + 32 * sg + 16) = (v4u){v0p[4], v0p[5], v0p[6], v0p[7]};
      *(v4u*)(VTp + (2 * dp + 1) * TS + 32 * sg) = (v4u){v1p[0], v1p[1], v1p[2], v1p[3]}; *(v4u*)(VTp + (2 * dp + 1) * TS + 32 * sg + 16) = (v4u){v1p[4], v1p[5], v1p[6], v1p[7]}; }
    __syncthreads();
    {
        f32x4 pa[5];
#pragma unroll
        for (int i = 0; i < 5; ++i) pa[i] = (f32x4){0.f, 0.f, 0.f, 0.f};
#pragma unroll
        for (int kk = 0; kk < 4; ++kk) if (kk < NK) {
            const bf16x8 qf = lds_frag(QSp + (16 * lw + r) * QP + (32 * kk + 8 * g) * 2);
#pragma unroll
            for (int nt = 0; nt < 4; ++nt) if (nt <= lw) pa[nt] = mfma16(lds_frag(KSp + (16 * nt + r) * QP + (32 * kk + 8 * g) * 2), qf, pa[nt]);
            if (!GLA) pa[4] = mfma16(lds_frag(KSp + (64 + r) * QP + (32 * kk + 8 * g) * 2), qf, pa[4]);
        }
        const int t = 16 * lw + r;
        float rsc = 1.f; if (!GLA) rsc = rsf[t];
        float rs = 0.f;
#pragma unroll
        for (int nt = 0; nt < 4; ++nt) {
            f32x4 p = (f32x4){0.f, 0.f, 0.f, 0.f};
            if (nt <= lw) {
#pragma unroll
                for (int j = 0; j < 4; ++j) { const int s = 16 * nt + 4 * g + j; p[j] = (s <= t) ? pa[nt][j] * rsc : 0.f; }
            }
            rs += (p[0] + p[1]) + (p[2] + p[3]);
            *(v2u*)(PSp + t * TS + (16 * nt + 4 * g) * 2) = (v2u){pg8::cvt_pk_bf16(p[0], p[1]), pg8::cvt_pk_bf16(p[2], p[3])};
        }
        if (!GLA) {
            rs += __shfl_xor(rs, 16); rs += __shfl_xor(rs, 32);
            if (g == 0) { const float den = scf[t] * pa[4][0] + rs; dinvf[t] = __builtin_amdgcn_rcpf(fmaxf(fabsf(den), enf[t])); }
        }
    }
    __syncthreads();
    f32x4 hv[4][2];
    {
        f32x4 aV[4][2], aC[4][2];
#pragma unroll
        for (int mt = 0; mt < 4; ++mt)
#pragma unroll
            for (int n2 = 0; n2 < 2; ++n2) { aV[mt][n2] = (f32x4){0.f, 0.f, 0.f, 0.f}; aC[mt][n2] = (f32x4){0.f, 0.f, 0.f, 0.f}; }
#pragma unroll
        for (int kk = 0; kk < 2; ++kk) {
            bf16x8 vf[2];
#pragma unroll
            for (int n2 = 0; n2 < 2; ++n2) vf[n2] = lds_frag(VTp + (32 * lw + 16 * n2 + r) * TS + (32 * kk + 8 * g) * 2);
#pragma unroll
            for (int mt = 0; mt < 4; ++mt) { const bf16x8 pf = lds_frag(PSp + (16 * mt + r) * TS + (32 * kk + 8 * g) * 2);
#pragma unroll
                for (int n2 = 0; n2 < 2; ++n2) aV[mt][n2] = mfma16(vf[n2], pf, aV[mt][n2]); }
        }
#pragma unroll
        for (int kk = 0; kk < 4; ++kk) if (kk < NK)
#pragma unroll
            for (int mt = 0; mt < 4; ++mt) { const bf16x8 qf = lds_frag(QSp + (16 * mt + r) * QP + (32 * kk + 8 * g) * 2);
#pragma unroll
                for (int n2 = 0; n2 < 2; ++n2) aC[mt][n2] = mfma16(cfr[n2][kk], qf, aC[mt][n2]); }
#pragma unroll
        for (int mt = 0; mt < 4; ++mt) { const int t = 16 * mt + r;
            float sc = 1.f, di = 1.f; if (!GLA) { sc = scf[t]; di = dinvf[t]; }
            float s = 0.f;
#pragma unroll
            for (int n2 = 0; n2 < 2; ++n2) { hv[mt][n2] = (aC[mt][n2] * sc + aV[mt][n2]) * di;
                s += (hv[mt][n2][0] * hv[mt][n2][0] + hv[mt][n2][1] * hv[mt][n2][1]) + (hv[mt][n2][2] * hv[mt][n2][2] + hv[mt][n2][3] * hv[mt][n2][3]); }
            s += __shfl_xor(s, 16); s += __shfl_xor(s, 32);
            if (g == 0) ssq[t * 4 + lw] = s; }
    }
    __syncthreads();
    {
        const float* gn = (GLA ? G_GHEAD : G_MHEAD) + h * 128;
#pragma unroll
        for (int mt = 0; mt < 4; ++mt) { const int t = 16 * mt + r; const f32x4 s4 = *(const f32x4*)(ssq + 4 * t);
            const float rn = rsqrt_fast(((s4[0] + s4[1]) + (s4[2] + s4[3])) * (1.f / 128.f) + EPS);
#pragma unroll
            for (int n2 = 0; n2 < 2; ++n2) { const int e = 32 * lw + 16 * n2 + 4 * g;
                const v2u gw = gwq[mt][n2];
                const f32x4 g4 = *(const f32x4*)(gn + e);
                float gt[4] = {bflo(gw[0]), bfhi(gw[0]), bflo(gw[1]), bfhi(gw[1])}; float o[4];
#pragma unroll
                for (int j = 0; j < 4; ++j) { const float sg_ = sigmoidf(gt[j]); o[j] = hv[mt][n2][j] * rn * g4[j] * (GLA ? gt[j] * sg_ : sg_); }
                *(v2u*)(R1B + (rowb + t) * D + (GLA ? 512 : 0) + h * 128 + e) = (v2u){pg8::cvt_pk_bf16(o[0], o[1]), pg8::cvt_pk_bf16(o[2], o[3])}; } }
    }
    __syncthreads();
}

template <int K, int RT>
__device__ __forceinline__ void skinny_acc(const bf16* A, const bf16* Bt, int nsl, f32x4 (&acc)[RT], int w, int r, int g) {
    constexpr int KW = K / 8, NKS = KW / 32, KBMAX = RT <= 2 ? 8 : 4, KB = NKS < KBMAX ? NKS : KBMAX;
    const bf16* ap = A + (size_t)r * K + w * KW + 8 * g;
    const bf16* bp = Bt + (size_t)(nsl * 16 + r) * K + w * KW + 8 * g;
#pragma unroll 1
    for (int ks = 0; ks < NKS; ks += KB) {
        bf16x8 bfr[KB], afr[RT][KB];
#pragma unroll
        for (int kk = 0; kk < KB; ++kk) { bfr[kk] = *(const bf16x8*)(bp + 32 * (ks + kk));
#pragma unroll
            for (int rt = 0; rt < RT; ++rt) afr[rt][kk] = *(const bf16x8*)(ap + (size_t)rt * 16 * K + 32 * (ks + kk)); }
#pragma unroll
        for (int kk = 0; kk < KB; ++kk)
#pragma unroll
            for (int rt = 0; rt < RT; ++rt) acc[rt] = mfma16(bfr[kk], afr[rt][kk], acc[rt]);
    }
}
template <int RT> __device__ __forceinline__ void skinny_put(float* red, const f32x4 (&acc)[RT], int w, int r, int g) {
#pragma unroll
    for (int rt = 0; rt < RT; ++rt) *(f32x4*)(red + w * (RT * 256) + (16 * rt + r) * 16 + 4 * g) = acc[rt];
}
template <int RT> __device__ __forceinline__ f32x4 skinny_get(const float* red, int row, int c4) {
    f32x4 v = (f32x4){0.f, 0.f, 0.f, 0.f};
#pragma unroll
    for (int q = 0; q < 8; ++q) v += *(const f32x4*)(red + q * (RT * 256) + row * 16 + 4 * c4);
    return v;
}
template <int RT> __device__ __forceinline__ void zeroacc(f32x4 (&acc)[RT]) {
#pragma unroll
    for (int i = 0; i < RT; ++i) acc[i] = (f32x4){0.f, 0.f, 0.f, 0.f};
}
__device__ __forceinline__ float quad_sum(float s) { s += __shfl_xor(s, 1); s += __shfl_xor(s, 2); return s; }
__device__ __forceinline__ v2u pack4(f32x4 v) { return (v2u){pg8::cvt_pk_bf16(v[0], v[1]), pg8::cvt_pk_bf16(v[2], v[3])}; }
template <bool RES_BF16>
__device__ __forceinline__ void skinny_res(Frame& F, const bf16* A, const bf16* Bt, int K4096, const void* res, bf16* ob, float* ss, const float* rsq) {
    float* red = (float*)F.ldsg; const int tid = F_TID, lane = F_LANE, w = F_WAVE, r = lane & 15, g = lane >> 4, lrow = tid >> 2, c4 = tid & 3;
    for (int it = blockIdx.x; it < 4 * (D / 16); it += F.G) { const int nsl = it >> 2, r0 = 32 * (it & 3);
        f32x4 acc[2]; zeroacc<2>(acc);
        if (K4096) skinny_acc<FF, 2>(A + (size_t)r0 * FF, Bt, nsl, acc, w, r, g); else skinny_acc<D, 2>(A + (size_t)r0 * D, Bt, nsl, acc, w, r, g);
        skinny_put<2>(red, acc, w, r, g); LBAR();
        if (tid < 128) { const int row = r0 + lrow;
            const size_t off = (size_t)row * D + nsl * 16 + 4 * c4;
            f32x4 rv;
            if constexpr (RES_BF16) { const v2u rw = *(const v2u*)((const bf16*)res + off); rv = (f32x4){bflo(rw.x), bfhi(rw.x), bflo(rw.y), bfhi(rw.y)}; }
            else rv = *(const f32x4*)((const float*)res + off);
            float q = 1.f; if constexpr (RES_BF16) q = __builtin_amdgcn_rcpf(rsq[row] * (1.f / D) + EPS);
            const f32x4 v = skinny_get<2>(red, lrow, c4) * q + rv;
            *(v2u*)(ob + off) = pack4(v);
            const float s = quad_sum((v[0] * v[0] + v[1] * v[1]) + (v[2] * v[2] + v[3] * v[3]));
            if (c4 == 0) atomicAdd(ss + row, s); }
        LBAR();
    }
}
__device__ __forceinline__ void skinny_up(Frame& F, const bf16* A, const bf16* Bt, bf16* U) {
    float* red = (float*)F.ldsg; const int tid = F_TID, lane = F_LANE, w = F_WAVE, r = lane & 15, g = lane >> 4, row = tid >> 2, c4 = tid & 3;
    for (int sl = blockIdx.x; sl < FF / 16; sl += F.G) {
        f32x4 acc[8]; zeroacc<8>(acc);
        skinny_acc<D, 8>(A, Bt, sl, acc, w, r, g);
        skinny_put<8>(red, acc, w, r, g); LBAR();
        f32x4 v = skinny_get<8>(red, row, c4);
#pragma unroll
        for (int j = 0; j < 4; ++j) { const float a = fmaxf(v[j], 0.f); v[j] = a * a; }
        *(v2u*)(U + (size_t)row * FF + sl * 16 + 4 * c4) = pack4(v);
        LBAR();
    }
}
__device__ __forceinline__ void skinny_ple(Frame& F, const bf16* pbs, const bf16* Wple, const bf16* x2b, const bf16* Wpg, const float* ss2, bf16* x3b, float* ss3,
                                           const bool FUSE, float* ysm, const float* gfin, float* slots  , unsigned* qcnt  ) {
    float* red = (float*)F.ldsg; float* red2 = red + 8 * 512; const int tid = F_TID, lane = F_LANE, w = F_WAVE, r = lane & 15, g = lane >> 4, lrow = tid >> 2, c4 = tid & 3;
    for (int it = blockIdx.x; it < 4 * (D / 16); it += F.G) { const int nsl = it >> 2, rq = it & 3, r0 = 32 * rq;
        f32x4 acc[2]; zeroacc<2>(acc);
        skinny_acc<DPLE, 2>(pbs + (size_t)r0 * DPLE, Wple, nsl, acc, w, r, g); skinny_put<2>(red2, acc, w, r, g);
        zeroacc<2>(acc);
        skinny_acc<D, 2>(x2b + (size_t)r0 * D, Wpg, nsl, acc, w, r, g); skinny_put<2>(red, acc, w, r, g); LBAR();
        const int row = r0 + (lrow & 31);
        const size_t off = (size_t)row * D + nsl * 16 + 4 * c4;
        f32x4 v = (f32x4){0.f, 0.f, 0.f, 0.f};
        if (tid < 128) {
            const float rs = rsqrt_fast(ss2[row] * (1.f / D) + EPS);
            const f32x4 gt = skinny_get<2>(red, lrow, c4) * rs, pp = skinny_get<2>(red2, lrow, c4); const v2u xw = *(const v2u*)(x2b + off);
            v = (f32x4){bflo(xw.x), bfhi(xw.x), bflo(xw.y), bfhi(xw.y)};
#pragma unroll
            for (int j = 0; j < 4; ++j) v[j] += pp[j] * sigmoidf(gt[j]);
            const float sq = quad_sum((v[0] * v[0] + v[1] * v[1]) + (v[2] * v[2] + v[3] * v[3]));
            if (!FUSE) { *(v2u*)(x3b + off) = pack4(v); if (c4 == 0) atomicAdd(ss3 + row, sq); }
            else if (c4 == 0) __hip_atomic_store(slots + row * 64 + nsl, sq, __ATOMIC_RELAXED, __HIP_MEMORY_SCOPE_AGENT);
        }
        if (FUSE) {
            asm volatile("s_waitcnt vmcnt(0)" ::: "memory");
            __syncthreads();
            if (tid == 0) { __hip_atomic_fetch_add(qcnt + 64 * rq, 1u, __ATOMIC_RELAXED, __HIP_MEMORY_SCOPE_AGENT);
                unsigned sp = 0;
                while (__hip_atomic_load(qcnt + 64 * rq, __ATOMIC_RELAXED, __HIP_MEMORY_SCOPE_AGENT) < (unsigned)(D / 16)) { __builtin_amdgcn_s_sleep(2); if (++sp > (1u << 22)) break; }
                __builtin_amdgcn_fence(__ATOMIC_ACQUIRE, "agent");
                asm volatile("s_waitcnt vmcnt(0)" ::: "memory"); }
            __syncthreads();
            if (tid < 128) { float t = 0.f;
#pragma unroll
                for (int q = 0; q < 16; ++q) t += __hip_atomic_load(slots + row * 64 + 16 * c4 + q, __ATOMIC_RELAXED, __HIP_MEMORY_SCOPE_AGENT);
                t = quad_sum(t);
                const float rn = rsqrt_fast(t * (1.f / D) + EPS);
                *(f32x4*)(ysm + off) = v * rn * *(const f32x4*)(gfin + nsl * 16 + 4 * c4); }
        }
        LBAR();
    }
}

constexpr int NPHASE = 9;

__global__ void __launch_bounds__(NWAVES * 64, 2) mk_fwd(Args args) {
    extern __shared__ __attribute__((aligned(16))) unsigned char lds[];
    Frame F;
    F.lds = (LAS unsigned char*)lds; F.ldsg = (char*)lds;
    F.G = gridDim.x;
    F.a = (CArgs*)__builtin_amdgcn_kernarg_segment_ptr();
    unsigned char* ws = F.a->ws;
    volatile LAS unsigned* MISC = (volatile LAS unsigned*)(F.lds + MISC_OFF);
    for (int u = F_TID; u < 64; u += NWAVES * 64) MISC[u] = 0u;
    __syncthreads();
    XcdBarrier bar; bar.bar = (unsigned*)(ws + CTL_BAR_B); bar.x = 0; bar.st = nullptr;
    bar = xcd_barrier_post((unsigned*)(ws + CTL_BAR_B), MISC + 8);
    const int lo = F.a->ph_lo, hi = F.a->ph_hi;
#define IN(k) (lo <= (k) && (k) < hi)
#define SEAM(k) do { if (IN(k) && IN((k) + 1)) xcd_barrier(bar); } while (0)

    if (IN(0)) { p0_prologue(F); SEAM(0); }
    if (IN(1)) {
        pg8::Gemm g{R1B, WIN_T, MR, PS, D}; pg8::StaticOrder S; S.init(MR, PS, F.G, (int)blockIdx.x);
        EpiProj E{PROJ, PS};
        pg8::gemm_phase<EpiProj, pg8::StaticOrder, PG8_ALIGN, PG8_SP2>(F.lds, g, S, E);
        SEAM(1);
    }
    if (IN(2)) {
        const int bx = blockIdx.x;
        for (int it = bx; it < NB * NCH; it += F.G) p2p_item(F, it >> 5, it & 31);
        xcd_barrier(bar);

#define P2A_CHAINS() do { const int cb_ = bx & 63; if (cb_ < 32) chain_mlstm(F, cb_ >> 2, cb_ & 3, bx >> 6); else chain_gla(F, (cb_ - 32) >> 2, (cb_ - 32) & 3, bx >> 6); } while (0)
#define P2A_SAMPLES() do { float* Wl = (float*)(F.ldsg + F_WAVE * 2048); \
              for (int it = (bx - 128) * NWAVES + F_WAVE; it < MSMP * 8; it += (F.G - 128) * NWAVES) sample_item(F, it >> 3, it & 7, Wl, F_LANE); } while (0)
        if (bx < 128) { P2A_CHAINS(); }
        else {
            const int nb = F.G - 128, gb = bx - 128;
            P2A_SAMPLES();
            for (int i = gb * 512 + F_TID; i < NB * 3 * 1024 + MSMP * 3 * 1024; i += nb * 512) {
                if (i < NB * 3 * 1024) { const int b = i / 3072, j = (i / 1024) % 3, ch = i & 1023; OUTP[O_CVP + i] = bf2f(PROJ[((size_t)b * SEQ + SEQ - 3 + j) * PS + ch]); }
                else { const int k = i - NB * 3 * 1024, n = k / 3072, j = (k / 1024) % 3, ch = k & 1023;
                    OUTP[O_CVS + k] = j < 2 ? ST_CONV[(size_t)n * 3072 + (j + 1) * 1024 + ch] : bf2f(PROJ[((size_t)MP + n) * PS + ch]); }
            }
            __syncthreads();
            late_weight_copies(F, gb, nb);
        }
        SEAM(2);
    }
    if (IN(3)) {
        const int hb = F_WAVE >> 2, ltid = F_TID & 255, lw = F_WAVE & 3;
        char* L = F.ldsg + hb * P2B_HALF;
        for (int it = 0; it * 2 * F.G < 2048; ++it) {
            const int u = (it * F.G + (int)blockIdx.x) * 2 + hb;
            if (u - hb >= 2048) break;
            p2b_unit(F, u, u >= 1024, L, ltid, lw, F_LANE);
        }
        SEAM(3);
    }
    if (IN(4)) {
        pg8::Gemm g{R1B, WOUT_T, MP, D, D}; pg8::StaticOrder S; S.init(MP, D, F.G, (int)blockIdx.x);
        EpiRes<false> E{X_P, X1B, SS1, nullptr};
        pg8::gemm_phase<EpiRes<false>, pg8::StaticOrder, PG8_ALIGN, PG8_SP2>(F.lds, g, S, E);
        skinny_res<false>(F, R1B + (size_t)MP * D, WOUT_T, 0, X_S, X1B + (size_t)MP * D, SS1 + MP, nullptr);
        SEAM(4);
    }
    if (IN(5)) {
        pg8::Gemm g{X1B, W1_T, MP, FF, D}; pg8::StaticOrder S; S.init(MP, FF, F.G, (int)blockIdx.x);
        EpiU E{UBUF};
        const bool skinny_first = (blockIdx.x & 8) != 0;
        if (skinny_first) skinny_up(F, X1B + (size_t)MP * D, W1_T, UBUF + (size_t)MP * FF);
        pg8::gemm_phase<EpiU, pg8::StaticOrder, PG8_ALIGN, PG8_SP2>(F.lds, g, S, E);
        if (!skinny_first) skinny_up(F, X1B + (size_t)MP * D, W1_T, UBUF + (size_t)MP * FF);
        SEAM(5);
    }
    if (IN(6)) {
        pg8::Gemm g{UBUF, W2_T, MP, D, FF}; pg8::StaticOrder S; S.init(MP, D, F.G, (int)blockIdx.x);
        EpiRes<true> E{X1B, R1B, SS2, SS1};
        pg8::gemm_phase<EpiRes<true>, pg8::StaticOrder, PG8_ALIGN, PG8_SP2>(F.lds, g, S, E);

        skinny_res<true>(F, UBUF + (size_t)MP * FF, W2_T, 1, X1B + (size_t)MP * D, R1B + (size_t)MP * D, SS2 + MP, SS1 + MP);
        SEAM(6);
    }
    if (IN(7)) {
        { pg8::Gemm g{PBUF, WPLE_T, MP, D, DPLE}; pg8::StaticOrder S; S.init(MP, D, F.G, (int)blockIdx.x);
          EpiProj E{PPB, D};
          pg8::gemm_phase<EpiProj, pg8::StaticOrder, PG8_ALIGN, PG8_SP2>(F.lds, g, S, E); }
        { pg8::Gemm g{R1B, WPG_T, MP, D, D}; pg8::StaticOrder S; S.init(MP, D, F.G, (int)blockIdx.x);
          EpiPleFinal E{R1B, PPB, OUTP, SS2, G_FINAL, (float*)(WSB + WS_XBUF), (unsigned*)(WSB + CTL_PCNT_B)};
          pg8::gemm_phase<EpiPleFinal, pg8::StaticOrder, false, PG8_SP2>(F.lds, g, S, E); }
        const bool fuse_s = F.G >= 4 * (D / 16);
        skinny_ple(F, PBUF + (size_t)MP * DPLE, WPLE_T, R1B + (size_t)MP * D, WPG_T, SS2 + MP, X1B + (size_t)MP * D, SS3 + MP,
                   fuse_s, OUTP + (size_t)MP * D, G_FINAL, (float*)(WSB + WS_XBUF + 262144), (unsigned*)(WSB + CTL_PCNT_B) + 64 * 64);
        if (!fuse_s) SEAM(7);
    }
    if (IN(8) && F.G < 4 * (D / 16)) {
        const int gw = blockIdx.x * NWAVES + F_WAVE, NGW = F.G * NWAVES;
        for (int m = MP + gw; m < MV; m += NGW) {
            const GAS v2u* xr = (const GAS v2u*)(X1B + (size_t)m * D) + F_LANE; GAS f32x4* yo = (GAS f32x4*)(OUTP + (size_t)m * D) + F_LANE;
            const float r = rsqrt_fast(SS3[m] * (1.f / D) + EPS);
#pragma unroll
            for (int j = 0; j < 4; ++j) { const f32x4 gf = ((const GAS f32x4*)G_FINAL)[F_LANE + 64 * j]; const v2u xw = xr[64 * j];
                yo[64 * j] = (f32x4){bflo(xw.x), bfhi(xw.x), bflo(xw.y), bfhi(xw.y)} * r * gf; }
        }

    }
#undef IN
#undef SEAM
}

extern "C" void kernel_launch(void* const* d_in, const int* in_sizes, int n_in, void* d_out, int out_size, void* d_ws, size_t ws_size, hipStream_t stream) {
    static int grid = 0;
    if (grid == 0) {
        if (n_in != 26 || ws_size < WS_END) { fprintf(stderr, "kernel_launch: unexpected n_in %d / ws %zu\n", n_in, ws_size); grid = -1; return; }
        int dev = 0, cus = 0, per_cu = 0;
        if (hipGetDevice(&dev) != hipSuccess || hipDeviceGetAttribute(&cus, hipDeviceAttributeMultiprocessorCount, dev) != hipSuccess) { grid = -1; return; }
        if (hipFuncSetAttribute((const void*)mk_fwd, hipFuncAttributeMaxDynamicSharedMemorySize, LDS_BYTES) != hipSuccess) { fprintf(stderr, "kernel_launch: hipFuncSetAttribute failed\n"); grid = -1; return; }
        if (hipOccupancyMaxActiveBlocksPerMultiprocessor(&per_cu, (const void*)mk_fwd, NWAVES * 64, LDS_BYTES) != hipSuccess || per_cu < 1) { fprintf(stderr, "kernel_launch: occupancy query says %d\n", per_cu); per_cu = 1; }
        (void)hipGetLastError();
        grid = cus;
        if (grid > 256) grid = 256;
    }
    if (grid < 0) return;
    (void)hipMemsetAsync((char*)d_ws + WS_CTL, 0, CTL_ZERO_BYTES, stream);
    Args a{};
    for (int i = 0; i < 26; ++i) a.in[i] = (const float*)d_in[i];
    a.out = (float*)d_out; a.ws = (unsigned char*)d_ws;
    a.ph_lo = 0; a.ph_hi = NPHASE; a.li = 0;
    hipLaunchKernelGGL(mk_fwd, dim3(grid), dim3(NWAVES * 64), LDS_BYTES, stream, a);
}
```

Measured before the change: 676.1 us.

## Pipeline p2b units, split barrier, pair PLE GEMMs, and retune prologue/conv loops

Several independent changes are bundled. A split-phase XCD barrier lets sample blocks arrive early and wait later. The two PLE GEMMs are fused into one paired tile loop that prefetches the second GEMM's operands during the first, with the skinny PLE path moved ahead of it. The p2b chunk loop is restructured to prefetch the next unit's state, the GLA gate weights are staged in LDS, and the conv loop is vectorized. Smaller tweaks add serpentine column ordering in the tile scheduler, double the rows per iteration in the prologue, and use an asymmetric deal of weight-transpose items. The aim is to cut barrier stalls and phase tails, at the cost of more register and LDS pressure and of paths that only apply when the grid has 256 blocks.

```diff
diff --git a/kernel.hip b/kernel.hip
--- a/kernel.hip
+++ b/kernel.hip
@@ -25,7 +25,9 @@
         const long L = (long)i * G + c; if (L >= nwg) return false;
         int wgid = (int)L; { const int q = nwg / NXCD, r = nwg % NXCD, xcd = wgid % NXCD, off = wgid / NXCD; wgid = (xcd < r ? xcd * (q + 1) : r * (q + 1) + (xcd - r) * q) + off; }
         const int nig = WGM * nN, gid = wgid / nig, fm = gid * WGM, gsz = (nM - fm) < WGM ? (nM - fm) : WGM;
-        u.pm = fm + ((wgid % nig) % gsz); u.pn = (wgid % nig) / gsz; return true;
+        u.pm = fm + ((wgid % nig) % gsz); u.pn = (wgid % nig) / gsz;
+        if (gid & 1) u.pn = nN - 1 - u.pn;
+        return true;
     }
     __device__ __forceinline__ void a_ready(const Unit&) const {}
     __device__ __forceinline__ void done(const Unit&) const {}
@@ -154,6 +156,96 @@
 #undef PG8_BAR
 #undef PG8_SCHED
 }
+
+template <class Epi0, class Epi1>
+__device__ __forceinline__ void gemm_pair(PG8_LAS unsigned char* lds, const Gemm g0, const Gemm g1, const Unit cur, const Epi0& E0, const Epi1& E1) {
+    static_assert(Epi0::PERM == Epi1::PERM && !Epi0::AFTER_DRAIN && Epi1::AFTER_DRAIN, "gemm_pair epilogues");
+    int tid_ = threadIdx.x; asm volatile("" : "+v"(tid_));
+    const int tid = tid_, wid = __builtin_amdgcn_readfirstlane(tid >> 6), lane = tid & 63, wr = wid >> 2, wc = wid & 3, fr = lane & 15, fq = lane >> 4;
+    unsigned voffA[2], voffB[2];
+#define PG8_VOFF(KK) do { _Pragma("unroll") for (int i = 0; i < 2; ++i) { int R, C; stage_rc(tid * 16 + i * 8192, R, C); const int Rb = Epi0::PERM ? ((R & ~31) + perm32(R & 31)) : R; \
+        voffA[i] = (unsigned)(R * (KK) + C) * 2u; voffB[i] = (unsigned)(Rb * (KK) + C) * 2u; } } while (0)
+    PG8_VOFF(g0.K);
+    const size_t kstep = (size_t)(BK * 2);
+    size_t hstep = (size_t)HALF * g0.K * 2; const size_t hstepn = (size_t)HALF * g1.K * 2;
+    int nt = g0.K / BK;
+    const unsigned ldsw = (unsigned)wid * 1024u;
+    const int aoff = lds_byte(wr * 64 + fr, fq * 8), boff = lds_byte(wc * 32 + fr, fq * 8);
+#define PG8_SA(b, h) (((b) * 2 + (h)) * HTB)
+#define PG8_SB(b, h) ((4 + (b) * 2 + (h)) * HTB)
+#define PG8_STAGE(bufoff, gbase, voff) do { _Pragma("unroll") for (int _i = 0; _i < 2; ++_i) \
+        __builtin_amdgcn_global_load_lds((const unsigned*)((const char*)(gbase) + (voff)[_i]), (PG8_LAS unsigned*)(lds + (bufoff) + ldsw + _i * 8192), 16, 0, 0); } while (0)
+#define PG8_LDA(dst, b, h) do { _Pragma("unroll") for (int m = 0; m < 4; ++m) _Pragma("unroll") for (int k = 0; k < 2; ++k) dst[m][k] = *(const PG8_LAS bf16x8*)(lds + PG8_SA(b, h) + aoff + m * 2048 + k * 1024); } while (0)
+#define PG8_LDB(dst, b, h) do { _Pragma("unroll") for (int n = 0; n < 2; ++n) _Pragma("unroll") for (int k = 0; k < 2; ++k) dst[n][k] = *(const PG8_LAS bf16x8*)(lds + PG8_SB(b, h) + boff + n * 2048 + k * 1024); } while (0)
+#define PG8_MMA(ai, bj, At, Bt) do { __builtin_amdgcn_s_setprio(1); _Pragma("unroll") for (int m = 0; m < 4; ++m) _Pragma("unroll") for (int n = 0; n < 2; ++n) _Pragma("unroll") for (int k = 0; k < 2; ++k) \
+        acc[ai][bj][m][n] = __builtin_amdgcn_mfma_f32_16x16x32_bf16(Bt[n][k], At[m][k], acc[ai][bj][m][n], 0, 0, 0); __builtin_amdgcn_s_setprio(0); } while (0)
+#define PG8_WAIT_V(n) asm volatile("s_waitcnt vmcnt(" #n ")" ::: "memory")
+#define PG8_WAIT_L(n) asm volatile("s_waitcnt lgkmcnt(" #n ")" ::: "memory")
+#define PG8_BAR __builtin_amdgcn_s_barrier()
+#define PG8_SCHED __builtin_amdgcn_sched_barrier(0)
+    f32x4 acc[2][2][4][2];
+#pragma unroll
+    for (int a = 0; a < 2; ++a)
+#pragma unroll
+        for (int b = 0; b < 2; ++b)
+#pragma unroll
+            for (int m = 0; m < 4; ++m)
+#pragma unroll
+                for (int n = 0; n < 2; ++n) acc[a][b][m][n] = (f32x4){0.f, 0.f, 0.f, 0.f};
+    bf16x8 At[4][2], B0[2][2], B1[2][2];
+    const char* cA = (const char*)g0.A + (size_t)cur.pm * 2 * hstep; const char* cB = (const char*)g0.Bt + (size_t)cur.pn * 2 * hstep;
+    const char* const nA1 = (const char*)g1.A + (size_t)cur.pm * 2 * hstepn; const char* const nB1 = (const char*)g1.Bt + (size_t)cur.pn * 2 * hstepn;
+    PG8_STAGE(PG8_SB(0, 0), cB, voffB); PG8_STAGE(PG8_SB(0, 1), cB + hstep, voffB); PG8_STAGE(PG8_SA(0, 0), cA, voffA); PG8_STAGE(PG8_SA(0, 1), cA + hstep, voffA);
+    if (wr == 1) PG8_BAR;
+    PG8_WAIT_V(2); PG8_BAR;
+    PG8_STAGE(PG8_SB(1, 0), cB + kstep, voffB); PG8_STAGE(PG8_SA(1, 0), cA + kstep, voffA); PG8_STAGE(PG8_SB(1, 1), cB + hstep + kstep, voffB);
+    PG8_WAIT_V(6); PG8_BAR;
+    for (int ui = 0; ui < 2; ++ui) {
+        const bool has_next = (ui == 0);
+        for (int t = 0; t < nt; t += 2) {
+            const bool last = (t == nt - 2), nx = last && has_next;
+            const char* a1 = cA + (size_t)(t + 1) * kstep;
+            const char* a2 = last ? (has_next ? nA1 : cA) : cA + (size_t)(t + 2) * kstep; const char* b2 = last ? (has_next ? nB1 : cB) : cB + (size_t)(t + 2) * kstep;
+            const char* a3 = a2 + kstep; const char* b3 = b2 + kstep;
+            PG8_LDB(B0, 0, 0); PG8_LDB(B1, 0, 1); PG8_SCHED; PG8_LDA(At, 0, 0); PG8_STAGE(PG8_SA(1, 1), a1 + hstep, voffA);
+            if (nx) { PG8_VOFF(g1.K); hstep = hstepn; }
+            PG8_WAIT_V(8); PG8_WAIT_L(0); PG8_BAR; PG8_MMA(0, 0, At, B0); PG8_MMA(0, 1, At, B1); PG8_BAR; PG8_SCHED;
+            PG8_LDA(At, 0, 1); PG8_STAGE(PG8_SB(0, 0), b2, voffB); PG8_STAGE(PG8_SB(0, 1), b2 + hstep, voffB); PG8_STAGE(PG8_SA(0, 0), a2, voffA);
+            PG8_WAIT_V(8); PG8_WAIT_L(0); PG8_BAR; PG8_MMA(1, 0, At, B0); PG8_MMA(1, 1, At, B1); PG8_BAR; PG8_SCHED;
+            PG8_LDB(B0, 1, 0); PG8_LDB(B1, 1, 1); PG8_SCHED; PG8_LDA(At, 1, 0); PG8_STAGE(PG8_SA(0, 1), a2 + hstep, voffA);
+            PG8_WAIT_V(8); PG8_WAIT_L(0); PG8_BAR; PG8_MMA(0, 0, At, B0); PG8_MMA(0, 1, At, B1); PG8_BAR; PG8_SCHED;
+            PG8_LDA(At, 1, 1); PG8_STAGE(PG8_SB(1, 0), b3, voffB); PG8_STAGE(PG8_SB(1, 1), b3 + hstep, voffB); PG8_STAGE(PG8_SA(1, 0), a3, voffA);
+            PG8_WAIT_V(8); PG8_WAIT_L(0); PG8_BAR; PG8_MMA(1, 0, At, B0); PG8_MMA(1, 1, At, B1); PG8_BAR; PG8_SCHED;
+        }
+        if (wr == 0) PG8_BAR;
+        if (!has_next) break;
+        { int t2 = threadIdx.x; asm volatile("" : "+v"(t2)); const int l2 = t2 & 63; E0(acc, cur, wr, wc, l2 & 15, l2 >> 4); }
+#pragma unroll
+        for (int a = 0; a < 2; ++a)
+#pragma unroll
+            for (int b = 0; b < 2; ++b)
+#pragma unroll
+                for (int m = 0; m < 4; ++m)
+#pragma unroll
+                    for (int n = 0; n < 2; ++n) acc[a][b][m][n] = (f32x4){0.f, 0.f, 0.f, 0.f};
+        cA = nA1; cB = nB1; nt = g1.K / BK;
+        if (wr == 1) PG8_BAR;
+    }
+    PG8_WAIT_V(0);
+    PG8_BAR;
+    { int t2 = threadIdx.x; asm volatile("" : "+v"(t2)); const int l2 = t2 & 63; E1.fused(acc, cur, wr, wc, l2 & 15, l2 >> 4, lds, wid, l2); }
+#undef PG8_VOFF
+#undef PG8_SA
+#undef PG8_SB
+#undef PG8_STAGE
+#undef PG8_LDA
+#undef PG8_LDB
+#undef PG8_MMA
+#undef PG8_WAIT_V
+#undef PG8_WAIT_L
+#undef PG8_BAR
+#undef PG8_SCHED
+}
 }
 
 #ifndef PG8_SP2
@@ -163,6 +255,7 @@
 #define PG8_ALIGN true
 #endif
 
+typedef float f32x2 __attribute__((ext_vector_type(2)));
 constexpr int NWAVES = 8;
 constexpr int D = 1024, SEQ = 2048, NB = 8, MP = NB * SEQ  , MSMP = 128  , MV = MP + MSMP  , MR = 16640  ;
 constexpr int FF = 4096, DPLE = 256, NCH = SEQ / 64  ;
@@ -253,10 +346,47 @@
             const unsigned tg = og / nx;
             if (og + 1u == (tg + 1u) * nx) xb_add(&bar[XB_TOPGEN], 1u);
             else XB_SPIN(xb_ld(&bar[XB_TOPGEN]) == tg, bar);
+            xb_add(&bar[XB_XGEN(b.x)], 1u);
             __builtin_amdgcn_fence(__ATOMIC_ACQUIRE, "agent");
-            xb_add(&bar[XB_XGEN(b.x)], 1u);
             asm volatile("s_waitcnt vmcnt(0)" ::: "memory");
         } else {
+            XB_SPIN(xb_ld(&bar[XB_XGEN(b.x)]) == gen, bar);
+            __builtin_amdgcn_fence(__ATOMIC_ACQUIRE, "agent");
+            asm volatile("s_waitcnt vmcnt(0)" ::: "memory");
+        }
+    }
+    __syncthreads();
+}
+
+__device__ __forceinline__ void xcd_barrier_arrive(const XcdBarrier& b) {
+    asm volatile("s_waitcnt vmcnt(0)" ::: "memory");
+    __syncthreads();
+    if (threadIdx.x == 0) {
+        unsigned* bar = b.bar;
+        __builtin_amdgcn_s_waitcnt(0);
+        unsigned nloc = b.st[0], nx = b.st[1];
+        if (nloc == 0u) { xcd_barrier_complete(bar, b.x, nloc, nx); b.st[0] = nloc; b.st[1] = nx; }
+        const unsigned old = xb_add(&bar[XB_XSUB(b.x)], 1u);
+        const unsigned gen = old / nloc;
+        if (old + 1u == (gen + 1u) * nloc) {
+            __builtin_amdgcn_fence(__ATOMIC_RELEASE, "agent");
+            asm volatile("s_waitcnt vmcnt(0)" ::: "memory");
+            const unsigned og = xb_add(&bar[XB_TOP], 1u);
+            const unsigned tg = og / nx;
+            if (og + 1u == (tg + 1u) * nx) xb_add(&bar[XB_TOPGEN], 1u);
+            else XB_SPIN(xb_ld(&bar[XB_TOPGEN]) == tg, bar);
+            xb_add(&bar[XB_XGEN(b.x)], 1u);
+            __builtin_amdgcn_fence(__ATOMIC_ACQUIRE, "agent");
+            asm volatile("s_waitcnt vmcnt(0)" ::: "memory");
+            b.st[2] = 0xffffffffu;
+        } else b.st[2] = gen;
+    }
+}
+__device__ __forceinline__ void xcd_barrier_makeup(const XcdBarrier& b) {
+    if (threadIdx.x == 0) {
+        unsigned* bar = b.bar;
+        const unsigned gen = b.st[2];
+        if (gen != 0xffffffffu) {
             XB_SPIN(xb_ld(&bar[XB_XGEN(b.x)]) == gen, bar);
             __builtin_amdgcn_fence(__ATOMIC_ACQUIRE, "agent");
             asm volatile("s_waitcnt vmcnt(0)" ::: "memory");
@@ -394,16 +524,16 @@
 __device__ __forceinline__ void p0_prologue(Frame& F) {
     LAS float* scr = (LAS float*)(F.lds + F_WAVE * 16384);
     const int gw = blockIdx.x * NWAVES + F_WAVE, NGW = F.G * NWAVES, lane = F_LANE;
-    for (int m0 = gw; m0 < MV; m0 += 4 * NGW) {
-        f32x4 v[4][4]; f32x4 pv[4];
-#pragma unroll
-        for (int q = 0; q < 4; ++q) { const int m = m0 + q * NGW; if (m < MV) {
+    for (int m0 = gw; m0 < MV; m0 += 8 * NGW) {
+        f32x4 v[8][4]; f32x4 pv[8];
+#pragma unroll
+        for (int q = 0; q < 8; ++q) { const int m = m0 + q * NGW; if (m < MV) {
             const float* xrow = m < MP ? X_P + (size_t)m * D : X_S + (size_t)(m - MP) * D; const float* prow = m < MP ? P_P + (size_t)m * DPLE : P_S + (size_t)(m - MP) * DPLE;
 #pragma unroll
             for (int j = 0; j < 4; ++j) v[q][j] = __builtin_nontemporal_load((const GAS f32x4*)xrow + lane + 64 * j);
             pv[q] = __builtin_nontemporal_load((const GAS f32x4*)prow + lane); } }
 #pragma unroll
-        for (int q = 0; q < 4; ++q) { const int m = m0 + q * NGW; if (m < MV) {
+        for (int q = 0; q < 8; ++q) { const int m = m0 + q * NGW; if (m < MV) {
             float s = 0.f;
 #pragma unroll
             for (int j = 0; j < 4; ++j) s += (v[q][j].x * v[q][j].x + v[q][j].y * v[q][j].y) + (v[q][j].z * v[q][j].z + v[q][j].w * v[q][j].w);
@@ -422,7 +552,11 @@
     constexpr int NB_D = D / 32, NB_FF = FF / 32;
     constexpr int I_OUT = (D / 64) * NB_D, I_1 = (D / 64) * NB_FF, I_2 = (FF / 64) * NB_D, I_PG = I_OUT, I_PLE = (DPLE / 64) * NB_D;
     constexpr int NITEMS = I_OUT + I_1 + I_2 + I_PG + I_PLE;
-    for (int it = gw; it < NITEMS; it += NGW) {
+    static_assert(NITEMS == 41 * 128, "item deal");
+    const bool asym = (nwg == 128);
+    const int w_ = F_WAVE, nsl = asym ? (w_ < 4 ? 4 : (w_ == 4 ? 7 : 6)) : (NITEMS - gw + NGW - 1) / NGW;
+    for (int k = 0; k < nsl; ++k) {
+        const int it = asym ? ((w_ < 4 ? w_ + 4 * k : (k < 6 ? 16 + (w_ - 4) + 4 * k : 40)) * nwg + wg) : gw + k * NGW;
         int r = it;
         if (r < I_OUT) { p0_transpose_item<0>(W_OUT, D, D, WOUT_T, nullptr, scr, r, NB_D, lane); continue; } r -= I_OUT;
         if (r < I_1) { p0_transpose_item<0>(W1, D, FF, W1_T, G_MLP, scr, r, NB_FF, lane); continue; } r -= I_1;
@@ -621,53 +755,77 @@
       float ga[16];
 #pragma unroll
       for (int i = 0; i < 4; ++i) { ga[2 * i] = bflo(ga0[i]); ga[2 * i + 1] = bfhi(ga0[i]); ga[8 + 2 * i] = bflo(ga1[i]); ga[8 + 2 * i + 1] = bfhi(ga1[i]); }
-      cfloat* wa = W_A2 + colb; cfloat* ba = B_A + colb; float* ebl = EBLG + (size_t)(bh * NCH + c) * 64 + d0;
+      cfloat* ba = B_A + colb; float* ebl = EBLG + (size_t)(bh * NCH + c) * 64 + d0;
       unsigned* myq = (unsigned*)(QL + lane * GP + 2 * colb); unsigned* myk = (unsigned*)(KL + lane * GP + 2 * colb);
+      float* WAL = (float*)(F.ldsg + 69632);
+#pragma unroll
+      for (int i = 0; i < 2; ++i) { const int q = (tid >> 6) + 8 * i, col4 = (tid & 63) * 4; const f32x4 wv_ = *(const f32x4*)(IN_F(13) + q * 256 + col4);
+          float* d_ = WAL + (((col4 >> 5) * 16 + ((col4 & 31) >> 1)) * 16 + q) * 2;
+          *(f32x2*)d_ = (f32x2){wv_[0], wv_[1]}; *(f32x2*)(d_ + 32) = (f32x2){wv_[2], wv_[3]}; }
       LBAR();
+      const float* wl = WAL + w * 512;
+      f32x4 wA[8], wB[8];
+#pragma unroll
+      for (int i = 0; i < 8; ++i) wA[i] = *(const f32x4*)(wl + 4 * i);
+#define P2P_GLA_PAIR(j, wv) do { f32x2 z = (f32x2){ba[2 * (j)], ba[2 * (j) + 1]}; \
+          _Pragma("unroll") for (int q = 0; q < 16; ++q) z = (f32x2){ga[q], ga[q]} * (f32x2){wv[q >> 1][2 * (q & 1)], wv[q >> 1][2 * (q & 1) + 1]} + z; \
+          const float b0 = wave_scan_sum(logsig(z.x) * (1.f / 16.f), lane), b1 = wave_scan_sum(logsig(z.y) * (1.f / 16.f), lane); \
+          const f32x2 e = (f32x2){__expf(b0), __expf(b1)}, ei = (f32x2){__expf(-b0), __expf(-b1)}; \
+          if (lane == 63) { ebl[2 * (j)] = e.x; ebl[2 * (j) + 1] = e.y; } \
+          const unsigned qw = myq[(j)], kw = myk[(j)]; \
+          const f32x2 qn = (f32x2){bflo(qw), bfhi(qw)} * e, kn = (f32x2){bflo(kw), bfhi(kw)} * ei; \
+          myq[(j)] = pk2(qn.x, qn.y); myk[(j)] = pk2(kn.x, kn.y); } while (0)
 #pragma unroll 1
-      for (int j = 0; j < 16; ++j) {
-          float z0 = ba[2 * j], z1 = ba[2 * j + 1];
-#pragma unroll
-          for (int q = 0; q < 16; ++q) { z0 += ga[q] * wa[q * 256 + 2 * j]; z1 += ga[q] * wa[q * 256 + 2 * j + 1]; }
-          const float b0 = wave_scan_sum(logsig(z0) * (1.f / 16.f), lane), b1 = wave_scan_sum(logsig(z1) * (1.f / 16.f), lane);
-          if (lane == 63) { ebl[2 * j] = __expf(b0); ebl[2 * j + 1] = __expf(b1); }
-          const unsigned qw = myq[j], kw = myk[j];
-          myq[j] = pk2(bflo(qw) * __expf(b0), bfhi(qw) * __expf(b1)); myk[j] = pk2(bflo(kw) * __expf(-b0), bfhi(kw) * __expf(-b1));
+      for (int j = 0; j < 16; j += 2) {
+#pragma unroll
+          for (int i = 0; i < 8; ++i) wB[i] = *(const f32x4*)(wl + 32 * (j + 1) + 4 * i);
+          P2P_GLA_PAIR(j, wA);
+          if (j + 2 < 16) {
+#pragma unroll
+              for (int i = 0; i < 8; ++i) wA[i] = *(const f32x4*)(wl + 32 * (j + 2) + 4 * i);
+          }
+          P2P_GLA_PAIR(j + 1, wB);
       }
+#undef P2P_GLA_PAIR
       LBAR();
 #pragma unroll
       for (int i = 0; i < 4; ++i) { const int pc = tid + 512 * i, r_ = pc >> 5, c16 = pc & 31;
           *(v4u*)(SCR + SC_QG + (row0 + r_) * 256 + 8 * c16) = *(const v4u*)(QL + r_ * GP + 16 * c16); *(v4u*)(SCR + SC_KG + (row0 + r_) * 256 + 8 * c16) = *(const v4u*)(KL + r_ * GP + 16 * c16); } }
     {
       const int isk = tid >> 8, pc = tid & 255, h = pc >> 6, ch = isk * 512 + 2 * pc;
-      float cw[4][2], cb[2];
-#pragma unroll
-      for (int j = 0; j < 4; ++j) { cw[j][0] = CONV_W[j * 1024 + ch]; cw[j][1] = CONV_W[j * 1024 + ch + 1]; }
-      cb[0] = CONV_B[ch]; cb[1] = CONV_B[ch + 1];
+      f32x2 cw2[4], cb2;
+#pragma unroll
+      for (int j = 0; j < 4; ++j) cw2[j] = (f32x2){CONV_W[j * 1024 + ch], CONV_W[j * 1024 + ch + 1]};
+      cb2 = (f32x2){CONV_B[ch], CONV_B[ch + 1]};
       const bf16* src = P + row0 * PS + (isk ? C_MK : C_MQ) + 2 * pc;
       bf16* dst = SCR + (isk ? SC_KW : SC_QP) + row0 * 512 + 2 * pc;
-      unsigned cur[19], nxt[16];
-#pragma unroll
-      for (int i = 0; i < 3; ++i) cur[i] = (c > 0) ? *(const unsigned*)(src + (long)(i - 3) * PS) : 0u;
+      f32x2 x2[19]; unsigned nxt[16];
+#pragma unroll
+      for (int i = 0; i < 3; ++i) { const unsigned cv = (c > 0) ? *(const unsigned*)(src + (long)(i - 3) * PS) : 0u; x2[i] = (f32x2){bflo(cv), bfhi(cv)}; }
 #pragma unroll
       for (int i = 0; i < 16; ++i) nxt[i] = *(const unsigned*)(src + (long)i * PS);
 #pragma unroll 1
       for (int gq = 0; gq < 4; ++gq) {
 #pragma unroll
-          for (int i = 0; i < 16; ++i) cur[3 + i] = nxt[i];
+          for (int i = 0; i < 16; ++i) x2[3 + i] = (f32x2){bflo(nxt[i]), bfhi(nxt[i])};
           if (gq < 3) {
 #pragma unroll
               for (int i = 0; i < 16; ++i) nxt[i] = *(const unsigned*)(src + (long)(16 * (gq + 1) + i) * PS);
           }
-#pragma unroll
-          for (int i = 0; i < 16; ++i) { float a0 = cb[0], a1 = cb[1];
-#pragma unroll
-              for (int j = 0; j < 4; ++j) { a0 += cw[j][0] * bflo(cur[i + j]); a1 += cw[j][1] * bfhi(cur[i + j]); }
-              a0 = a0 * sigmoidf(a0); a1 = a1 * sigmoidf(a1);
-              if (isk) { const float wk = WKL[h * 64 + 16 * gq + i]; a0 *= wk; a1 *= wk; }
-              *(unsigned*)(dst + (size_t)(16 * gq + i) * 512) = pk2(a0, a1); }
-#pragma unroll
-          for (int i = 0; i < 3; ++i) cur[i] = cur[16 + i];
+          f32x4 wk4[4];
+#pragma unroll
+          for (int i = 0; i < 4; ++i) wk4[i] = isk ? *(const f32x4*)(WKL + h * 64 + 16 * gq + 4 * i) : (f32x4){1.f, 1.f, 1.f, 1.f};
+#pragma unroll
+          for (int i = 0; i < 16; ++i) { f32x2 a = cb2;
+#pragma unroll
+              for (int j = 0; j < 4; ++j) a = cw2[j] * x2[i + j] + a;
+              const f32x2 t = a * -1.4426950408889634f;
+              const f32x2 d = (f32x2){__builtin_amdgcn_exp2f(t.x), __builtin_amdgcn_exp2f(t.y)} + 1.f;
+              a = a * (f32x2){__builtin_amdgcn_rcpf(d.x), __builtin_amdgcn_rcpf(d.y)};
+              a = a * wk4[i >> 2][i & 3];
+              *(unsigned*)(dst + (size_t)(16 * gq + i) * 512) = pk2(a.x, a.y); }
+#pragma unroll
+          for (int i = 0; i < 3; ++i) x2[i] = x2[16 + i];
       } }
     LBAR();
 }
@@ -821,12 +979,18 @@
 
 __device__ __forceinline__ void sample_item(Frame& F, int n, int hh, float* Wl, int lane) {
     asm volatile("" : "+v"(lane));
-    float* qv = Wl; float* kv = Wl + 128; float* vv = Wl + 256; float* al = Wl + 384;
+    float* qv = Wl; float* kv = Wl + 128; float* vv = Wl + 256; float* al = Wl + 384; float* bw = Wl + 512;
     const size_t row = (size_t)MP + n;
     const bf16* Pr = PROJ + row * PS;
     const bool gla = hh >= 4; const int h = hh & 3;
     const int e4 = lane & 31, dh = lane >> 5;
     float cs = 1.f, wkk = 1.f, dinv = 1.f;
+    const int nrow = gla ? 32 : 64;
+    const float* S0 = gla ? ST_S + ((size_t)n * 4 + h) * 8192 + (size_t)(32 * dh) * 128 + 4 * e4 : ST_C + ((size_t)n * 4 + h) * 16384 + (size_t)(64 * dh) * 128 + 4 * e4;
+    float* Sn = gla ? OUTP + O_SS + ((size_t)n * 4 + h) * 8192 + (size_t)(32 * dh) * 128 + 4 * e4 : OUTP + O_CS + ((size_t)n * 4 + h) * 16384 + (size_t)(64 * dh) * 128 + 4 * e4;
+    f32x4 ca[8], cb[8];
+#pragma unroll
+    for (int i = 0; i < 8; ++i) ca[i] = __builtin_nontemporal_load((const f32x4*)(S0 + i * 128));
     if (!gla) {
         float qk2[2][2];
 #pragma unroll
@@ -846,32 +1010,31 @@
         dinv = __builtin_amdgcn_rcpf(fmaxf(fabsf(den), __expf(-mn)));
         float* nsO = OUTP + O_NS + ((size_t)n * 4 + h) * 128; nsO[lane] = cs * n00 + wkk * qk2[1][0]; nsO[lane + 64] = cs * n01 + wkk * qk2[1][1];
         if (lane == 0) OUTP[O_MS + n * 4 + h] = mn;
+        al[lane] = cs; al[lane + 64] = cs; bw[lane] = wkk * qk2[1][0]; bw[lane + 64] = wkk * qk2[1][1];
     } else {
         qv[lane] = bf2f(Pr[C_GQ + h * 64 + lane]); kv[lane] = bf2f(Pr[C_GK + h * 64 + lane]);
         vv[lane] = bf2f(Pr[C_GV + h * 128 + lane]); vv[lane + 64] = bf2f(Pr[C_GV + h * 128 + lane + 64]);
         { const int col = h * 64 + lane; float z = B_A[col];
 #pragma unroll
           for (int q = 0; q < 16; ++q) z += bf2f(Pr[C_SM + 8 + q]) * IN_F(13)[q * 256 + col];
-          al[lane] = __expf(logsig(z) * (1.f / 16.f)); }
+          al[lane] = __expf(logsig(z) * (1.f / 16.f)); bw[lane] = bf2f(Pr[C_GK + h * 64 + lane]); }
     }
     asm volatile("s_waitcnt lgkmcnt(0)" ::: "memory");
     const f32x4 v4 = *(const f32x4*)(vv + 4 * e4);
     f32x4 hp = (f32x4){0.f, 0.f, 0.f, 0.f};
-    if (!gla) {
-        const float* C0 = ST_C + ((size_t)n * 4 + h) * 16384 + (size_t)(64 * dh) * 128 + 4 * e4; float* Cn = OUTP + O_CS + ((size_t)n * 4 + h) * 16384 + (size_t)(64 * dh) * 128 + 4 * e4;
-        for (int i0 = 0; i0 < 64; i0 += 8) { f32x4 c0[8];
-#pragma unroll
-            for (int i = 0; i < 8; ++i) c0[i] = __builtin_nontemporal_load((const f32x4*)(C0 + (i0 + i) * 128));
-#pragma unroll
-            for (int i = 0; i < 8; ++i) { const int d = 64 * dh + i0 + i; const f32x4 cn = c0[i] * cs + v4 * (wkk * kv[d]); __builtin_nontemporal_store(cn, (f32x4*)(Cn + (i0 + i) * 128)); hp += cn * qv[d]; } }
-    } else {
-        const float* S0 = ST_S + ((size_t)n * 4 + h) * 8192 + (size_t)(32 * dh) * 128 + 4 * e4; float* Sn = OUTP + O_SS + ((size_t)n * 4 + h) * 8192 + (size_t)(32 * dh) * 128 + 4 * e4;
-        for (int i0 = 0; i0 < 32; i0 += 8) { f32x4 c0[8];
-#pragma unroll
-            for (int i = 0; i < 8; ++i) c0[i] = __builtin_nontemporal_load((const f32x4*)(S0 + (i0 + i) * 128));
-#pragma unroll
-            for (int i = 0; i < 8; ++i) { const int d = 32 * dh + i0 + i; const f32x4 sn = c0[i] * al[d] + v4 * kv[d]; __builtin_nontemporal_store(sn, (f32x4*)(Sn + (i0 + i) * 128)); hp += sn * qv[d]; } }
-    }
+#define SMP_BATCH(c, base) do { _Pragma("unroll") for (int i = 0; i < 8; ++i) { const int d = nrow * dh + (base) + i; const f32x4 cn = c[i] * al[d] + v4 * bw[d]; \
+        __builtin_nontemporal_store(cn, (f32x4*)(Sn + ((base) + i) * 128)); hp += cn * qv[d]; } } while (0)
+    for (int i0 = 0; i0 < nrow; i0 += 16) {
+#pragma unroll
+        for (int i = 0; i < 8; ++i) cb[i] = __builtin_nontemporal_load((const f32x4*)(S0 + (i0 + 8 + i) * 128));
+        SMP_BATCH(ca, i0);
+        if (i0 + 16 < nrow) {
+#pragma unroll
+            for (int i = 0; i < 8; ++i) ca[i] = __builtin_nontemporal_load((const f32x4*)(S0 + (i0 + 16 + i) * 128));
+        }
+        SMP_BATCH(cb, i0 + 8);
+    }
+#undef SMP_BATCH
 #pragma unroll
     for (int j = 0; j < 4; ++j) hp[j] += __shfl_xor(hp[j], 32);
     hp = hp * dinv;
@@ -893,134 +1056,152 @@
 
 constexpr int P2B_QS = 0, P2B_KS = 64 * QS_P, P2B_VT = P2B_KS + 80 * QS_P, P2B_PS = P2B_VT + 128 * TS, P2B_FL = P2B_PS + 64 * TS, P2B_HALF = P2B_FL + 2560;
 static_assert(2 * P2B_HALF <= MISC_OFF, "P2b LDS");
-__device__ __forceinline__ void p2b_unit(Frame& F, int u, const bool GLA, char* L, int ltid, int lw, int lane) {
-    const int v = u & 1023, bh = v >> 5, c = v & 31, b = bh >> 2, h = bh & 3, r = lane & 15, g = lane >> 4;
-    const size_t rowb = (size_t)b * SEQ + c * 64;
+__device__ __forceinline__ void p2b_loop(Frame& F, char* L, int hb, int lw, int lane_in) {
     const bf16* P = PROJ;
     char* QSp = L + P2B_QS; char* KSp = L + P2B_KS; char* VTp = L + P2B_VT; char* PSp = L + P2B_PS;
     float* af = (float*)(L + P2B_FL); float* Mf = af + 64; float* scf = af + 128; float* enf = af + 192; float* dinvf = af + 256; float* ssq = af + 320;
-    const int QP = GLA ? TS : QS_P;
-    const int NK = GLA ? 2 : 4;
-    bf16x8 cfr[2][4];
-    { const bf16* CT = GLA ? CSG + (size_t)(bh * NCH + c) * 8192 : CSM + (size_t)(bh * NCH + c) * 16384;
-#pragma unroll
-      for (int n2 = 0; n2 < 2; ++n2)
-#pragma unroll
-          for (int kk = 0; kk < 4; ++kk) if (kk < NK) cfr[n2][kk] = *(const bf16x8*)(CT + ((2 * lw + n2) * (GLA ? 4 : 8) + 2 * kk + (g >> 1)) * 256 + r * 16 + 8 * (g & 1)); }
-    const int dp = ltid & 63, sg = ltid >> 6;
-    v2u gwq[4][2];
-#pragma unroll
-    for (int mt = 0; mt < 4; ++mt)
-#pragma unroll
-        for (int n2 = 0; n2 < 2; ++n2) gwq[mt][n2] = *(const v2u*)(P + (rowb + 16 * mt + r) * PS + (GLA ? C_GR : C_MO) + h * 128 + 32 * lw + 16 * n2 + 4 * g);
     float* rsf = ssq + 256;
-    if (!GLA) {
-        { const float a = GA_A[(size_t)bh * SEQ + c * 64 + lane], bc = GA_B[(size_t)bh * SEQ + c * 64 + lane];
-          const float pm = wave_scan_max(a, lane);
-          const float mc = MCS[bh * NCH + c], pmx = PMXG[bh * NCH + c], Mt = fmaxf(mc, pm);
-          if (lw == 0) { Mf[lane] = Mt; scf[lane] = __expf(mc - Mt); enf[lane] = __expf(-(bc + Mt)); rsf[lane] = __expf(pmx - Mt); } }
+    bf16x8 cfr[2][4]; v2u gwq[4][2]; v4u qq[4], kq[4]; unsigned vr[16]; float ga = 0.f, gbc = 0.f, gmc = 0.f, gpx = 0.f, gnc = 0.f;
+#define P2B_DEC(u_) const int v_ = (u_) & 1023, bh_ = v_ >> 5, c_ = v_ & 31, b_ = bh_ >> 2, h_ = bh_ & 3; const bool G_ = (u_) >= 1024; const size_t rowb_ = (size_t)b_ * SEQ + c_ * 64
+#define P2B_ISSUE_STAGE(u_) do { P2B_DEC(u_); \
+        if (!G_) { ga = GA_A[(size_t)bh_ * SEQ + c_ * 64 + lane]; gbc = GA_B[(size_t)bh_ * SEQ + c_ * 64 + lane]; gmc = MCS[bh_ * NCH + c_]; gpx = PMXG[bh_ * NCH + c_]; \
+            if (ltid < 128) gnc = NCS[(size_t)(bh_ * NCH + c_) * 128 + ltid]; \
+            _Pragma("unroll") for (int i = 0; i < 4; ++i) { const int pc = ltid + 256 * i, row = pc >> 4, c16 = pc & 15; \
+                qq[i] = *(const v4u*)(SCR + SC_QP + (rowb_ + row) * 512 + h_ * 128 + 8 * c16); kq[i] = *(const v4u*)(SCR + SC_KW + (rowb_ + row) * 512 + h_ * 128 + 8 * c16); } \
+        } else { \
+            _Pragma("unroll") for (int i = 0; i < 2; ++i) { const int pc = ltid + 256 * i, row = pc >> 3, c16 = pc & 7; \
+                qq[i] = *(const v4u*)(SCR + SC_QG + (rowb_ + row) * 256 + h_ * 64 + 8 * c16); kq[i] = *(const v4u*)(SCR + SC_KG + (rowb_ + row) * 256 + h_ * 64 + 8 * c16); } } \
+        _Pragma("unroll") for (int i = 0; i < 16; ++i) vr[i] = *(const unsigned*)(P + (rowb_ + 16 * sg + i) * PS + (G_ ? C_GV : C_MV) + h_ * 128 + 2 * dp); } while (0)
+#define P2B_ISSUE_CFR(u_) do { P2B_DEC(u_); (void)b_; (void)h_; (void)rowb_; \
+        const bf16* CT = G_ ? CSG + (size_t)(bh_ * NCH + c_) * 8192 : CSM + (size_t)(bh_ * NCH + c_) * 16384; \
+        _Pragma("unroll") for (int n2 = 0; n2 < 2; ++n2) _Pragma("unroll") for (int kk = 0; kk < 4; ++kk) if (kk < (G_ ? 2 : 4)) \
+            cfr[n2][kk] = *(const bf16x8*)(CT + ((2 * lw + n2) * (G_ ? 4 : 8) + 2 * kk + (g >> 1)) * 256 + r * 16 + 8 * (g & 1)); } while (0)
+#define P2B_ISSUE_GWQ(u_) do { P2B_DEC(u_); (void)b_; \
+        _Pragma("unroll") for (int mt = 0; mt < 4; ++mt) _Pragma("unroll") for (int n2 = 0; n2 < 2; ++n2) \
+            gwq[mt][n2] = *(const v2u*)(P + (rowb_ + 16 * mt + r) * PS + (G_ ? C_GR : C_MO) + h_ * 128 + 32 * lw + 16 * n2 + 4 * g); } while (0)
+#define P2B_LANES() int lane = lane_in; asm volatile("" : "+v"(lane)); const int r = lane & 15, g = lane >> 4, ltid = lw * 64 + lane, dp = lane, sg = lw
+    const int G2 = 2 * F.G;
+    int u = 2 * (int)blockIdx.x + hb;
+    if (u - hb >= 2048) return;
+    { P2B_LANES(); P2B_ISSUE_STAGE(u); P2B_ISSUE_CFR(u); P2B_ISSUE_GWQ(u); }
+    for (;;) {
+        P2B_LANES();
+        const int un = u + G2; const bool has_next = (un - hb) < 2048;
+        const int v = u & 1023, bh = v >> 5, c = v & 31, b = bh >> 2, h = bh & 3; const bool GLA = u >= 1024;
+        const size_t rowb = (size_t)b * SEQ + c * 64;
+        const int QP = GLA ? TS : QS_P;
+        const int NK = GLA ? 2 : 4;
+        if (!GLA) {
+            { const float pm = wave_scan_max(ga, lane);
+              const float Mt = fmaxf(gmc, pm);
+              if (lw == 0) { Mf[lane] = Mt; scf[lane] = __expf(gmc - Mt); enf[lane] = __expf(-(gbc + Mt)); rsf[lane] = __expf(gpx - Mt); } }
+#pragma unroll
+            for (int i = 0; i < 4; ++i) { const int pc = ltid + 256 * i, row = pc >> 4, c16 = pc & 15;
+                *(v4u*)(QSp + row * QS_P + 16 * c16) = qq[i]; *(v4u*)(KSp + row * QS_P + 16 * c16) = kq[i]; }
+            if (ltid < 128) *(bf16*)(KSp + 64 * QS_P + 2 * ltid) = (bf16)f2bf(gnc);
+            for (int i = ltid; i < 15 * 64; i += 256) *(unsigned*)(KSp + (65 + i / 64) * QS_P + 4 * (i & 63)) = 0u;
+        } else {
+#pragma unroll
+            for (int i = 0; i < 2; ++i) { const int pc = ltid + 256 * i, row = pc >> 3, c16 = pc & 7;
+                *(v4u*)(QSp + row * TS + 16 * c16) = qq[i]; *(v4u*)(KSp + row * TS + 16 * c16) = kq[i]; }
+        }
         {
-#pragma unroll
-          for (int i = 0; i < 4; ++i) { const int pc = ltid + 256 * i, row = pc >> 4, c16 = pc & 15;
-              const v4u qq = *(const v4u*)(SCR + SC_QP + (rowb + row) * 512 + h * 128 + 8 * c16), kk4 = *(const v4u*)(SCR + SC_KW + (rowb + row) * 512 + h * 128 + 8 * c16);
-              *(v4u*)(QSp + row * QS_P + 16 * c16) = qq; *(v4u*)(KSp + row * QS_P + 16 * c16) = kk4; } }
-        if (ltid < 128) *(bf16*)(KSp + 64 * QS_P + 2 * ltid) = (bf16)f2bf(NCS[(size_t)(bh * NCH + c) * 128 + ltid]);
-        for (int i = ltid; i < 15 * 64; i += 256) *(unsigned*)(KSp + (65 + i / 64) * QS_P + 4 * (i & 63)) = 0u;
-    } else {
-#pragma unroll
-        for (int i = 0; i < 2; ++i) { const int pc = ltid + 256 * i, row = pc >> 3, c16 = pc & 7;
-            const v4u qq = *(const v4u*)(SCR + SC_QG + (rowb + row) * 256 + h * 64 + 8 * c16), kk4 = *(const v4u*)(SCR + SC_KG + (rowb + row) * 256 + h * 64 + 8 * c16);
-            *(v4u*)(QSp + row * TS + 16 * c16) = qq; *(v4u*)(KSp + row * TS + 16 * c16) = kk4; }
-    }
-    {
-      unsigned vr[16];
-#pragma unroll
-      for (int i = 0; i < 16; ++i) vr[i] = *(const unsigned*)(P + (rowb + 16 * sg + i) * PS + (GLA ? C_GV : C_MV) + h * 128 + 2 * dp);
-      unsigned v0p[8], v1p[8];
-#pragma unroll
-      for (int i = 0; i < 16; i += 2) { v0p[i >> 1] = (vr[i] & 0xffffu) | (vr[i + 1] << 16); v1p[i >> 1] = (vr[i] >> 16) | (vr[i + 1] & 0xffff0000u); }
-      *(v4u*)(VTp + (2 * dp) * TS + 32 * sg) = (v4u){v0p[0], v0p[1], v0p[2], v0p[3]}; *(v4u*)(VTp + (2 * dp) * TS + 32 * sg + 16) = (v4u){v0p[4], v0p[5], v0p[6], v0p[7]};
-      *(v4u*)(VTp + (2 * dp + 1) * TS + 32 * sg) = (v4u){v1p[0], v1p[1], v1p[2], v1p[3]}; *(v4u*)(VTp + (2 * dp + 1) * TS + 32 * sg + 16) = (v4u){v1p[4], v1p[5], v1p[6], v1p[7]}; }
-    __syncthreads();
-    {
-        f32x4 pa[5];
-#pragma unroll
-        for (int i = 0; i < 5; ++i) pa[i] = (f32x4){0.f, 0.f, 0.f, 0.f};
-#pragma unroll
-        for (int kk = 0; kk < 4; ++kk) if (kk < NK) {
-            const bf16x8 qf = lds_frag(QSp + (16 * lw + r) * QP + (32 * kk + 8 * g) * 2);
-#pragma unroll
-            for (int nt = 0; nt < 4; ++nt) if (nt <= lw) pa[nt] = mfma16(lds_frag(KSp + (16 * nt + r) * QP + (32 * kk + 8 * g) * 2), qf, pa[nt]);
-            if (!GLA) pa[4] = mfma16(lds_frag(KSp + (64 + r) * QP + (32 * kk + 8 * g) * 2), qf, pa[4]);
-        }
-        const int t = 16 * lw + r;
-        float rsc = 1.f; if (!GLA) rsc = rsf[t];
-        float rs = 0.f;
-#pragma unroll
-        for (int nt = 0; nt < 4; ++nt) {
-            f32x4 p = (f32x4){0.f, 0.f, 0.f, 0.f};
-            if (nt <= lw) {
-#pragma unroll
-                for (int j = 0; j < 4; ++j) { const int s = 16 * nt + 4 * g + j; p[j] = (s <= t) ? pa[nt][j] * rsc : 0.f; }
+          unsigned v0p[8], v1p[8];
+#pragma unroll
+          for (int i = 0; i < 16; i += 2) { v0p[i >> 1] = (vr[i] & 0xffffu) | (vr[i + 1] << 16); v1p[i >> 1] = (vr[i] >> 16) | (vr[i + 1] & 0xffff0000u); }
+          *(v4u*)(VTp + (2 * dp) * TS + 32 * sg) = (v4u){v0p[0], v0p[1], v0p[2], v0p[3]}; *(v4u*)(VTp + (2 * dp) * TS + 32 * sg + 16) = (v4u){v0p[4], v0p[5], v0p[6], v0p[7]};
+          *(v4u*)(VTp + (2 * dp + 1) * TS + 32 * sg) = (v4u){v1p[0], v1p[1], v1p[2], v1p[3]}; *(v4u*)(VTp + (2 * dp + 1) * TS + 32 * sg + 16) = (v4u){v1p[4], v1p[5], v1p[6], v1p[7]}; }
+        LBAR();
+        if (has_next) P2B_ISSUE_STAGE(un);
+        {
+            f32x4 pa[5];
+#pragma unroll
+            for (int i = 0; i < 5; ++i) pa[i] = (f32x4){0.f, 0.f, 0.f, 0.f};
+#pragma unroll
+            for (int kk = 0; kk < 4; ++kk) if (kk < NK) {
+                const bf16x8 qf = lds_frag(QSp + (16 * lw + r) * QP + (32 * kk + 8 * g) * 2);
+#pragma unroll
+                for (int nt = 0; nt < 4; ++nt) if (nt <= lw) pa[nt] = mfma16(lds_frag(KSp + (16 * nt + r) * QP + (32 * kk + 8 * g) * 2), qf, pa[nt]);
+                if (!GLA) pa[4] = mfma16(lds_frag(KSp + (64 + r) * QP + (32 * kk + 8 * g) * 2), qf, pa[4]);
             }
-            rs += (p[0] + p[1]) + (p[2] + p[3]);
-            *(v2u*)(PSp + t * TS + (16 * nt + 4 * g) * 2) = (v2u){pg8::cvt_pk_bf16(p[0], p[1]), pg8::cvt_pk_bf16(p[2], p[3])};
-        }
-        if (!GLA) {
-            rs += __shfl_xor(rs, 16); rs += __shfl_xor(rs, 32);
-            if (g == 0) { const float den = scf[t] * pa[4][0] + rs; dinvf[t] = __builtin_amdgcn_rcpf(fmaxf(fabsf(den), enf[t])); }
-        }
-    }
-    __syncthreads();
-    f32x4 hv[4][2];
-    {
-        f32x4 aV[4][2], aC[4][2];
-#pragma unroll
-        for (int mt = 0; mt < 4; ++mt)
-#pragma unroll
-            for (int n2 = 0; n2 < 2; ++n2) { aV[mt][n2] = (f32x4){0.f, 0.f, 0.f, 0.f}; aC[mt][n2] = (f32x4){0.f, 0.f, 0.f, 0.f}; }
-#pragma unroll
-        for (int kk = 0; kk < 2; ++kk) {
-            bf16x8 vf[2];
-#pragma unroll
-            for (int n2 = 0; n2 < 2; ++n2) vf[n2] = lds_frag(VTp + (32 * lw + 16 * n2 + r) * TS + (32 * kk + 8 * g) * 2);
-#pragma unroll
-            for (int mt = 0; mt < 4; ++mt) { const bf16x8 pf = lds_frag(PSp + (16 * mt + r) * TS + (32 * kk + 8 * g) * 2);
-#pragma unroll
-                for (int n2 = 0; n2 < 2; ++n2) aV[mt][n2] = mfma16(vf[n2], pf, aV[mt][n2]); }
-        }
-#pragma unroll
-        for (int kk = 0; kk < 4; ++kk) if (kk < NK)
-#pragma unroll
-            for (int mt = 0; mt < 4; ++mt) { const bf16x8 qf = lds_frag(QSp + (16 * mt + r) * QP + (32 * kk + 8 * g) * 2);
-#pragma unroll
-                for (int n2 = 0; n2 < 2; ++n2) aC[mt][n2] = mfma16(cfr[n2][kk], qf, aC[mt][n2]); }
-#pragma unroll
-        for (int mt = 0; mt < 4; ++mt) { const int t = 16 * mt + r;
-            float sc = 1.f, di = 1.f; if (!GLA) { sc = scf[t]; di = dinvf[t]; }
-            float s = 0.f;
-#pragma unroll
-            for (int n2 = 0; n2 < 2; ++n2) { hv[mt][n2] = (aC[mt][n2] * sc + aV[mt][n2]) * di;
-                s += (hv[mt][n2][0] * hv[mt][n2][0] + hv[mt][n2][1] * hv[mt][n2][1]) + (hv[mt][n2][2] * hv[mt][n2][2] + hv[mt][n2][3] * hv[mt][n2][3]); }
-            s += __shfl_xor(s, 16); s += __shfl_xor(s, 32);
-            if (g == 0) ssq[t * 4 + lw] = s; }
-    }
-    __syncthreads();
-    {
-        const float* gn = (GLA ? G_GHEAD : G_MHEAD) + h * 128;
-#pragma unroll
-        for (int mt = 0; mt < 4; ++mt) { const int t = 16 * mt + r; const f32x4 s4 = *(const f32x4*)(ssq + 4 * t);
-            const float rn = rsqrt_fast(((s4[0] + s4[1]) + (s4[2] + s4[3])) * (1.f / 128.f) + EPS);
-#pragma unroll
-            for (int n2 = 0; n2 < 2; ++n2) { const int e = 32 * lw + 16 * n2 + 4 * g;
-                const v2u gw = gwq[mt][n2];
-                const f32x4 g4 = *(const f32x4*)(gn + e);
-                float gt[4] = {bflo(gw[0]), bfhi(gw[0]), bflo(gw[1]), bfhi(gw[1])}; float o[4];
-#pragma unroll
-                for (int j = 0; j < 4; ++j) { const float sg_ = sigmoidf(gt[j]); o[j] = hv[mt][n2][j] * rn * g4[j] * (GLA ? gt[j] * sg_ : sg_); }
-                *(v2u*)(R1B + (rowb + t) * D + (GLA ? 512 : 0) + h * 128 + e) = (v2u){pg8::cvt_pk_bf16(o[0], o[1]), pg8::cvt_pk_bf16(o[2], o[3])}; } }
-    }
-    __syncthreads();
+            const int t = 16 * lw + r;
+            float rsc = 1.f; if (!GLA) rsc = rsf[t];
+            float rs = 0.f;
+#pragma unroll
+            for (int nt = 0; nt < 4; ++nt) {
+                f32x4 p = (f32x4){0.f, 0.f, 0.f, 0.f};
+                if (nt <= lw) {
+#pragma unroll
+                    for (int j = 0; j < 4; ++j) { const int s_ = 16 * nt + 4 * g + j; p[j] = (s_ <= t) ? pa[nt][j] * rsc : 0.f; }
+                }
+                rs += (p[0] + p[1]) + (p[2] + p[3]);
+                *(v2u*)(PSp + t * TS + (16 * nt + 4 * g) * 2) = (v2u){pg8::cvt_pk_bf16(p[0], p[1]), pg8::cvt_pk_bf16(p[2], p[3])};
+            }
+            if (!GLA) {
+                rs += __shfl_xor(rs, 16); rs += __shfl_xor(rs, 32);
+                if (g == 0) { const float den = scf[t] * pa[4][0] + rs; dinvf[t] = __builtin_amdgcn_rcpf(fmaxf(fabsf(den), enf[t])); }
+            }
+        }
+        LBAR();
+        f32x4 hv[4][2];
+        {
+            f32x4 aV[4][2], aC[4][2];
+#pragma unroll
+            for (int mt = 0; mt < 4; ++mt)
+#pragma unroll
+                for (int n2 = 0; n2 < 2; ++n2) { aV[mt][n2] = (f32x4){0.f, 0.f, 0.f, 0.f}; aC[mt][n2] = (f32x4){0.f, 0.f, 0.f, 0.f}; }
+#pragma unroll
+            for (int kk = 0; kk < 2; ++kk) {
+                bf16x8 vf[2];
+#pragma unroll
+                for (int n2 = 0; n2 < 2; ++n2) vf[n2] = lds_frag(VTp + (32 * lw + 16 * n2 + r) * TS + (32 * kk + 8 * g) * 2);
+#pragma unroll
+                for (int mt = 0; mt < 4; ++mt) { const bf16x8 pf = lds_frag(PSp + (16 * mt + r) * TS + (32 * kk + 8 * g) * 2);
+#pragma unroll
+                    for (int n2 = 0; n2 < 2; ++n2) aV[mt][n2] = mfma16(vf[n2], pf, aV[mt][n2]); }
+                __builtin_amdgcn_sched_barrier(0);
+            }
+#pragma unroll
+            for (int kk = 0; kk < 4; ++kk) if (kk < NK)
+#pragma unroll
+                for (int mt = 0; mt < 4; ++mt) { const bf16x8 qf = lds_frag(QSp + (16 * mt + r) * QP + (32 * kk + 8 * g) * 2);
+#pragma unroll
+                    for (int n2 = 0; n2 < 2; ++n2) aC[mt][n2] = mfma16(cfr[n2][kk], qf, aC[mt][n2]); __builtin_amdgcn_sched_barrier(0); }
+            if (has_next) P2B_ISSUE_CFR(un);
+#pragma unroll
+            for (int mt = 0; mt < 4; ++mt) { const int t = 16 * mt + r;
+                float sc = 1.f, di = 1.f; if (!GLA) { sc = scf[t]; di = dinvf[t]; }
+                float s_ = 0.f;
+#pragma unroll
+                for (int n2 = 0; n2 < 2; ++n2) { hv[mt][n2] = (aC[mt][n2] * sc + aV[mt][n2]) * di;
+                    s_ += (hv[mt][n2][0] * hv[mt][n2][0] + hv[mt][n2][1] * hv[mt][n2][1]) + (hv[mt][n2][2] * hv[mt][n2][2] + hv[mt][n2][3] * hv[mt][n2][3]); }
+                s_ += __shfl_xor(s_, 16); s_ += __shfl_xor(s_, 32);
+                if (g == 0) ssq[t * 4 + lw] = s_; }
+        }
+        LBAR();
+        {
+            const float* gn = (GLA ? G_GHEAD : G_MHEAD) + h * 128;
+#pragma unroll
+            for (int mt = 0; mt < 4; ++mt) { const int t = 16 * mt + r; const f32x4 s4 = *(const f32x4*)(ssq + 4 * t);
+                const float rn = rsqrt_fast(((s4[0] + s4[1]) + (s4[2] + s4[3])) * (1.f / 128.f) + EPS);
+#pragma unroll
+                for (int n2 = 0; n2 < 2; ++n2) { const int e = 32 * lw + 16 * n2 + 4 * g;
+                    const v2u gw = gwq[mt][n2];
+                    const f32x4 g4 = *(const f32x4*)(gn + e);
+                    float gt[4] = {bflo(gw[0]), bfhi(gw[0]), bflo(gw[1]), bfhi(gw[1])}; float o[4];
+#pragma unroll
+                    for (int j = 0; j < 4; ++j) { const float sg_ = sigmoidf(gt[j]); o[j] = hv[mt][n2][j] * rn * g4[j] * (GLA ? gt[j] * sg_ : sg_); }
+                    *(v2u*)(R1B + (rowb + t) * D + (GLA ? 512 : 0) + h * 128 + e) = (v2u){pg8::cvt_pk_bf16(o[0], o[1]), pg8::cvt_pk_bf16(o[2], o[3])}; } }
+        }
+        if (has_next) P2B_ISSUE_GWQ(un);
+        if (!has_next) break;
+        u = un;
+    }
+#undef P2B_DEC
+#undef P2B_LANES
+#undef P2B_ISSUE_STAGE
+#undef P2B_ISSUE_CFR
+#undef P2B_ISSUE_GWQ
 }
 
 template <int K, int RT>
@@ -1159,10 +1340,11 @@
     if (IN(2)) {
         const int bx = blockIdx.x;
         for (int it = bx; it < NB * NCH; it += F.G) p2p_item(F, it >> 5, it & 31);
-        xcd_barrier(bar);
+        const bool early = (F.G == 256) && bx >= 128;
+        if (early) xcd_barrier_arrive(bar); else xcd_barrier(bar);
 
 #define P2A_CHAINS() do { const int cb_ = bx & 63; if (cb_ < 32) chain_mlstm(F, cb_ >> 2, cb_ & 3, bx >> 6); else chain_gla(F, (cb_ - 32) >> 2, (cb_ - 32) & 3, bx >> 6); } while (0)
-#define P2A_SAMPLES() do { float* Wl = (float*)(F.ldsg + F_WAVE * 2048); \
+#define P2A_SAMPLES() do { float* Wl = (float*)(F.ldsg + F_WAVE * 16384 + 12288);   \
               for (int it = (bx - 128) * NWAVES + F_WAVE; it < MSMP * 8; it += (F.G - 128) * NWAVES) sample_item(F, it >> 3, it & 7, Wl, F_LANE); } while (0)
         if (bx < 128) { P2A_CHAINS(); }
         else {
@@ -1173,19 +1355,15 @@
                 else { const int k = i - NB * 3 * 1024, n = k / 3072, j = (k / 1024) % 3, ch = k & 1023;
                     OUTP[O_CVS + k] = j < 2 ? ST_CONV[(size_t)n * 3072 + (j + 1) * 1024 + ch] : bf2f(PROJ[((size_t)MP + n) * PS + ch]); }
             }
-            __syncthreads();
             late_weight_copies(F, gb, nb);
+            if (early) xcd_barrier_makeup(bar);
         }
         SEAM(2);
     }
     if (IN(3)) {
         const int hb = F_WAVE >> 2, ltid = F_TID & 255, lw = F_WAVE & 3;
         char* L = F.ldsg + hb * P2B_HALF;
-        for (int it = 0; it * 2 * F.G < 2048; ++it) {
-            const int u = (it * F.G + (int)blockIdx.x) * 2 + hb;
-            if (u - hb >= 2048) break;
-            p2b_unit(F, u, u >= 1024, L, ltid, lw, F_LANE);
-        }
+        p2b_loop(F, L, hb, lw, F_LANE);
         SEAM(3);
     }
     if (IN(4)) {
@@ -1213,15 +1391,23 @@
         SEAM(6);
     }
     if (IN(7)) {
+        const bool fuse_s = F.G >= 4 * (D / 16);
+        skinny_ple(F, PBUF + (size_t)MP * DPLE, WPLE_T, R1B + (size_t)MP * D, WPG_T, SS2 + MP, X1B + (size_t)MP * D, SS3 + MP,
+                   fuse_s, OUTP + (size_t)MP * D, G_FINAL, (float*)(WSB + WS_XBUF + 262144), (unsigned*)(WSB + CTL_PCNT_B) + 64 * 64);
+        __syncthreads();
+        if (F.G == 256) {
+          pg8::Gemm g0{PBUF, WPLE_T, MP, D, DPLE}, g1{R1B, WPG_T, MP, D, D}; pg8::StaticOrder S; S.init(MP, D, F.G, (int)blockIdx.x);
+          EpiProj E0{PPB, D};
+          EpiPleFinal E1{R1B, PPB, OUTP, SS2, G_FINAL, (float*)(WSB + WS_XBUF), (unsigned*)(WSB + CTL_PCNT_B)};
+          pg8::Unit u; if (S.next(0, u)) pg8::gemm_pair<EpiProj, EpiPleFinal>(F.lds, g0, g1, u, E0, E1);
+        } else {
         { pg8::Gemm g{PBUF, WPLE_T, MP, D, DPLE}; pg8::StaticOrder S; S.init(MP, D, F.G, (int)blockIdx.x);
           EpiProj E{PPB, D};
           pg8::gemm_phase<EpiProj, pg8::StaticOrder, PG8_ALIGN, PG8_SP2>(F.lds, g, S, E); }
         { pg8::Gemm g{R1B, WPG_T, MP, D, D}; pg8::StaticOrder S; S.init(MP, D, F.G, (int)blockIdx.x);
           EpiPleFinal E{R1B, PPB, OUTP, SS2, G_FINAL, (float*)(WSB + WS_XBUF), (unsigned*)(WSB + CTL_PCNT_B)};
           pg8::gemm_phase<EpiPleFinal, pg8::StaticOrder, false, PG8_SP2>(F.lds, g, S, E); }
-        const bool fuse_s = F.G >= 4 * (D / 16);
-        skinny_ple(F, PBUF + (size_t)MP * DPLE, WPLE_T, R1B + (size_t)MP * D, WPG_T, SS2 + MP, X1B + (size_t)MP * D, SS3 + MP,
-                   fuse_s, OUTP + (size_t)MP * D, G_FINAL, (float*)(WSB + WS_XBUF + 262144), (unsigned*)(WSB + CTL_PCNT_B) + 64 * 64);
+        }
         if (!fuse_s) SEAM(7);
     }
     if (IN(8) && F.G < 4 * (D / 16)) {
```

After: 655.2 us. 1.03x faster.
